# Optimization experiments

Hardware: AMD Instinct MI355X
Metric: run time of the kernel (lower is better)

Reference implementation:

```python
"""One inference step (1 trunk layer) of a hybrid decoder: parallel RetNet retention + S5 diagonal SSM branches,
Griffin-style sigmoid-gated merge, sandwich RMSNorm. The same weights serve a prompt group and a sample group.

Inputs:
  x_prompt    (BATCH, SEQ, D_MODEL)          new sequences, positions 0..SEQ-1
  x_sample    (DEC_BATCH, DEC_SEQ, D_MODEL)  new tokens at positions PAST_LEN..PAST_LEN+DEC_SEQ-1
  state_ret   (DEPTH, DEC_BATCH, RET_HEADS, RET_DK, RET_DV)  retention recurrent state
  state_s5_re (DEPTH, DEC_BATCH, S5_GROUPS, S5_P)            S5 complex state, real part
  state_s5_im (DEPTH, DEC_BATCH, S5_GROUPS, S5_P)            S5 complex state, imaginary part
  weights (leading DEPTH axis).
Output tuple:
  (y_prompt (BATCH,SEQ,D_MODEL), y_sample (DEC_BATCH,DEC_SEQ,D_MODEL),
   ret_prompt (DEPTH,BATCH,H,DK,DV), s5_re_prompt (DEPTH,BATCH,G,P), s5_im_prompt (DEPTH,BATCH,G,P),
   ret_sample (DEPTH,DEC_BATCH,H,DK,DV), s5_re_sample (DEPTH,DEC_BATCH,G,P), s5_im_sample (DEPTH,DEC_BATCH,G,P))
"""
import math
import jax, jax.numpy as jnp
from jax import lax
import numpy as np

D_MODEL = 2048
BATCH = 4
SEQ = 2048
DEPTH = 1
DEC_BATCH = 128
DEC_SEQ = 1
PAST_LEN = 16384

RET_WIDTH = 1024
RET_HEADS = 8
RET_DK = RET_WIDTH // RET_HEADS
RET_DV = RET_WIDTH // RET_HEADS
RET_CHUNK = 128
ROPE_BASE = 10000.0
S5_WIDTH = 1024
S5_GROUP = 16
S5_GROUPS = S5_WIDTH // S5_GROUP
S5_P = 64
S5_CHUNK = 128
DT_MIN = 1e-3
DT_MAX = 1e-1
EPS = 1e-6
IN_COLS = 4 * RET_WIDTH + 2 * S5_WIDTH + 2 * D_MODEL


F32 = jnp.float32


def rmsnorm(x, g):
    xf = x.astype(F32)
    y = xf * lax.rsqrt(jnp.mean(xf * xf, axis=-1, keepdims=True) + EPS) * g.astype(F32)
    return y.astype(x.dtype)


def rope(x, pos):
    half = x.shape[-1] // 2
    inv = ROPE_BASE ** (-jnp.arange(half, dtype=F32) / half)
    ang = pos.astype(F32)[:, None] * inv[None, :]
    cos = jnp.cos(ang)[None, :, None, :]
    sin = jnp.sin(ang)[None, :, None, :]
    x1, x2 = x[..., :half], x[..., half:]
    return jnp.concatenate([x1 * cos - x2 * sin, x1 * sin + x2 * cos], axis=-1)


def ret_log_gamma():
    return jnp.log(1.0 - 2.0 ** (-5.0 - jnp.arange(RET_HEADS, dtype=F32)))


def retention_chunk(q, k, v, s0, lg):
    c = q.shape[2]
    idx = jnp.arange(c, dtype=F32)
    diff = idx[:, None] - idx[None, :]
    mask = jnp.where(diff[None] >= 0, jnp.exp(jnp.maximum(diff, 0.0)[None] * lg[:, None, None]), 0.0)
    scores = jnp.einsum('bhqd,bhkd->bhqk', q, k) * mask[None]
    inner = jnp.einsum('bhqk,bhkv->bhqv', scores, v)
    q_dec = q * jnp.exp((idx[None, :] + 1.0) * lg[:, None])[None, :, :, None]
    cross = jnp.einsum('bhqd,bhdv->bhqv', q_dec, s0)
    k_dec = k * jnp.exp((c - 1.0 - idx[None, :]) * lg[:, None])[None, :, :, None]
    s_new = jnp.exp(c * lg)[None, :, None, None] * s0 + jnp.einsum('bhkd,bhkv->bhdv', k_dec, v)
    return inner + cross, s_new


def retention(q, k, v, pos, s0):
    bn, L, _ = q.shape
    q = rope(q.reshape(bn, L, RET_HEADS, RET_DK).astype(F32), pos)
    k = rope(k.reshape(bn, L, RET_HEADS, RET_DK).astype(F32), pos) * (RET_DK ** -0.5)
    v = v.reshape(bn, L, RET_HEADS, RET_DV).astype(F32)
    lg = ret_log_gamma()
    c = RET_CHUNK if L % RET_CHUNK == 0 else L
    nc = L // c

    def to_chunks(t):
        return t.reshape(bn, nc, c, RET_HEADS, t.shape[-1]).transpose(1, 0, 3, 2, 4)

    def step(s, qkv):
        qc, kc, vc = qkv
        o, s = retention_chunk(qc, kc, vc, s, lg)
        return s, o

    s_fin, o = lax.scan(step, s0.astype(F32), (to_chunks(q), to_chunks(k), to_chunks(v)))
    o = o.transpose(1, 0, 3, 2, 4).reshape(bn, L, RET_HEADS, RET_DV)
    mu = jnp.mean(o, axis=-1, keepdims=True)
    var = jnp.mean(jnp.square(o - mu), axis=-1, keepdims=True)
    o = (o - mu) * lax.rsqrt(var + EPS)
    return o.reshape(bn, L, RET_WIDTH), s_fin


def s5_combine(e1, e2):
    a1r, a1i, b1r, b1i = e1
    a2r, a2i, b2r, b2i = e2
    ar = a1r * a2r - a1i * a2i
    ai = a1r * a2i + a1i * a2r
    br = a2r * b1r - a2i * b1i + b2r
    bi = a2r * b1i + a2i * b1r + b2i
    return ar, ai, br, bi


def s5(u, x0r, x0i, lam_re, lam_im, log_dt, b_re, b_im, c_re, c_im, d_skip, w_glu, b_glu):
    bn, L, _ = u.shape
    u = u.reshape(bn, L, S5_GROUPS, S5_GROUP).astype(F32)
    lr, li = lam_re.astype(F32), lam_im.astype(F32)
    dt = jnp.exp(log_dt.astype(F32))[:, None]
    mag = jnp.exp(lr * dt)
    abar_r = mag * jnp.cos(li * dt)
    abar_i = mag * jnp.sin(li * dt)
    nr, ni = abar_r - 1.0, abar_i
    den = lr * lr + li * li
    coef_r = (nr * lr + ni * li) / den
    coef_i = (ni * lr - nr * li) / den
    br, bi = b_re.astype(F32), b_im.astype(F32)
    bbar_r = coef_r[:, :, None] * br - coef_i[:, :, None] * bi
    bbar_i = coef_r[:, :, None] * bi + coef_i[:, :, None] * br
    cr, ci = c_re.astype(F32), c_im.astype(F32)
    dsk = d_skip.astype(F32)
    c = S5_CHUNK if L % S5_CHUNK == 0 else L
    nc = L // c
    uc = u.reshape(bn, nc, c, S5_GROUPS, S5_GROUP).transpose(1, 0, 2, 3, 4)

    def step(carry, u_c):
        xr0, xi0 = carry
        bur = jnp.einsum('gpn,bcgn->bcgp', bbar_r, u_c)
        bui = jnp.einsum('gpn,bcgn->bcgp', bbar_i, u_c)
        ar = jnp.broadcast_to(abar_r, bur.shape)
        ai = jnp.broadcast_to(abar_i, bur.shape)
        A_r, A_i, X_r, X_i = lax.associative_scan(s5_combine, (ar, ai, bur, bui), axis=1)
        xr = X_r + A_r * xr0[:, None] - A_i * xi0[:, None]
        xi = X_i + A_r * xi0[:, None] + A_i * xr0[:, None]
        y = (jnp.einsum('gnp,bcgp->bcgn', cr, xr) - jnp.einsum('gnp,bcgp->bcgn', ci, xi)
             + dsk[None, None] * u_c)
        return (xr[:, -1], xi[:, -1]), y

    (sr, si), y = lax.scan(step, (x0r.astype(F32), x0i.astype(F32)), uc)
    y = y.transpose(1, 0, 2, 3, 4).reshape(bn, L, S5_WIDTH)
    y = jax.nn.gelu(y)
    y = y * jax.nn.sigmoid(y @ w_glu.astype(F32) + b_glu.astype(F32))
    return y, sr, si


def layer(x, pos, s_ret, s_re, s_im, g_pre, w_in, w_pa, w_pb, w_out, g_post,
          lam_re, lam_im, log_dt, b_re, b_im, c_re, c_im, d_skip, w_glu, b_glu):
    h = rmsnorm(x, g_pre)
    proj = h @ w_in
    splits = np.cumsum([RET_WIDTH, RET_WIDTH, RET_WIDTH, RET_WIDTH, S5_WIDTH, S5_WIDTH, D_MODEL]).tolist()
    q, k, v, za, ub, zb, ga, gb = jnp.split(proj, splits, axis=-1)
    ya, s_ret_new = retention(q, k, v, pos, s_ret)
    ya = (ya * jax.nn.silu(za.astype(F32))).astype(x.dtype) @ w_pa
    yb, s_re_new, s_im_new = s5(ub, s_re, s_im, lam_re, lam_im, log_dt, b_re, b_im, c_re, c_im, d_skip, w_glu, b_glu)
    yb = (yb * jax.nn.silu(zb.astype(F32))).astype(x.dtype) @ w_pb
    merged = jax.nn.sigmoid(ga) * ya + jax.nn.sigmoid(gb) * yb
    out = merged @ w_out
    return x + rmsnorm(out, g_post), s_ret_new, s_re_new, s_im_new


def setup_inputs(seed: int = 0) -> dict:
    key = jax.random.key(seed)
    ks = jax.random.split(key, 24)
    nrm = jax.random.normal
    n = jnp.arange(S5_P, dtype=F32)
    return {
        'x_prompt': nrm(ks[0], (BATCH, SEQ, D_MODEL), F32),
        'x_sample': nrm(ks[1], (DEC_BATCH, DEC_SEQ, D_MODEL), F32),
        'state_ret': 0.5 * nrm(ks[2], (DEPTH, DEC_BATCH, RET_HEADS, RET_DK, RET_DV), F32),
        'state_s5_re': 0.1 * nrm(ks[3], (DEPTH, DEC_BATCH, S5_GROUPS, S5_P), F32),
        'state_s5_im': 0.1 * nrm(ks[4], (DEPTH, DEC_BATCH, S5_GROUPS, S5_P), F32),
        'g_pre': 1.0 + 0.05 * nrm(ks[5], (DEPTH, D_MODEL), F32),
        'w_in': nrm(ks[6], (DEPTH, D_MODEL, IN_COLS), F32) * D_MODEL ** -0.5,
        'w_pa': nrm(ks[7], (DEPTH, RET_WIDTH, D_MODEL), F32) * RET_WIDTH ** -0.5,
        'w_pb': nrm(ks[8], (DEPTH, S5_WIDTH, D_MODEL), F32) * S5_WIDTH ** -0.5,
        'w_out': nrm(ks[9], (DEPTH, D_MODEL, D_MODEL), F32) * D_MODEL ** -0.5,
        'g_post': 1.0 + 0.05 * nrm(ks[10], (DEPTH, D_MODEL), F32),
        's5_lam_re': -0.5 + 0.01 * nrm(ks[11], (DEPTH, S5_GROUPS, S5_P), F32),
        's5_lam_im': math.pi * n + 0.01 * nrm(ks[12], (DEPTH, S5_GROUPS, S5_P), F32),
        's5_log_dt': jax.random.uniform(ks[13], (DEPTH, S5_GROUPS), F32, math.log(DT_MIN), math.log(DT_MAX)),
        's5_b_re': nrm(ks[14], (DEPTH, S5_GROUPS, S5_P, S5_GROUP), F32) * (2 * S5_GROUP) ** -0.5,
        's5_b_im': nrm(ks[15], (DEPTH, S5_GROUPS, S5_P, S5_GROUP), F32) * (2 * S5_GROUP) ** -0.5,
        's5_c_re': nrm(ks[16], (DEPTH, S5_GROUPS, S5_GROUP, S5_P), F32) * S5_P ** -0.5,
        's5_c_im': nrm(ks[17], (DEPTH, S5_GROUPS, S5_GROUP, S5_P), F32) * S5_P ** -0.5,
        's5_d': nrm(ks[18], (DEPTH, S5_GROUPS, S5_GROUP), F32),
        's5_w_glu': nrm(ks[19], (DEPTH, S5_WIDTH, S5_WIDTH), F32) * S5_WIDTH ** -0.5,
        's5_b_glu': 0.01 * nrm(ks[20], (DEPTH, S5_WIDTH), F32),
    }


def reference(x_prompt, x_sample, state_ret, state_s5_re, state_s5_im, g_pre, w_in, w_pa, w_pb, w_out, g_post,
              s5_lam_re, s5_lam_im, s5_log_dt, s5_b_re, s5_b_im, s5_c_re, s5_c_im, s5_d, s5_w_glu, s5_b_glu):
    bp, lp, _ = x_prompt.shape
    ds = x_sample.shape[1]
    pos_p = jnp.arange(lp, dtype=jnp.int32)
    pos_s = PAST_LEN + jnp.arange(ds, dtype=jnp.int32)
    hp, hs = x_prompt, x_sample
    rp, rep, imp, rs, res, ims = [], [], [], [], [], []
    for l in range(DEPTH):
        w = (g_pre[l], w_in[l], w_pa[l], w_pb[l], w_out[l], g_post[l], s5_lam_re[l], s5_lam_im[l], s5_log_dt[l],
             s5_b_re[l], s5_b_im[l], s5_c_re[l], s5_c_im[l], s5_d[l], s5_w_glu[l], s5_b_glu[l])
        zr = jnp.zeros((bp, RET_HEADS, RET_DK, RET_DV), F32)
        zs = jnp.zeros((bp, S5_GROUPS, S5_P), F32)
        hp, a, b, c = layer(hp, pos_p, zr, zs, zs, *w)
        rp.append(a); rep.append(b); imp.append(c)
        hs, a, b, c = layer(hs, pos_s, state_ret[l], state_s5_re[l], state_s5_im[l], *w)
        rs.append(a); res.append(b); ims.append(c)
    return (hp, hs, jnp.stack(rp), jnp.stack(rep), jnp.stack(imp), jnp.stack(rs), jnp.stack(res), jnp.stack(ims))
```

## Files before the change

### kernel.hip

```cpp
#include <hip/hip_runtime.h>
#include <cstdio>
#include <cstdint>

#ifndef MK_N_LAUNCHES
#define MK_N_LAUNCHES 1
#endif
#ifndef PROBE_SEQ
#define PROBE_SEQ 0, 1, 2, 3, 4, 5, 6
#endif
#ifndef REP_PHASE
#define REP_PHASE -1
#endif

namespace pg8 {
#define PG8_LAS __attribute__((address_space(3)))
typedef unsigned short bf16_t;
typedef short bf16x8 __attribute__((ext_vector_type(8)));
typedef float f32x4 __attribute__((ext_vector_type(4)));
typedef float f32x2 __attribute__((ext_vector_type(2)));
typedef unsigned u32x4 __attribute__((ext_vector_type(4)));
typedef unsigned u32x2 __attribute__((ext_vector_type(2)));
constexpr int BM = 256, BK = 64, HALF = 128, HTB = HALF * BK * 2, STAGE_BYTES = 8 * HTB, NXCD = 8, WGM = 8;

__host__ __device__ __forceinline__ int lds_byte(int r, int c) { const int st = (r >> 4) * 2 + (c >> 5), rr = r & 15, cc = c & 31, ob = rr * 64 + cc * 2; return st * 1024 + (ob ^ (((ob >> 9) & 1) << 5)); }
__host__ __device__ __forceinline__ void stage_rc(int b, int& R, int& C) { const int st = b / 1024, sb = b % 1024, swz = sb ^ (((sb >> 9) & 1) << 5); R = (st >> 1) * 16 + swz / 64; C = (st & 1) * 32 + (swz % 64) / 2; }
__host__ __device__ __forceinline__ int perm32(int rho) { const int n = rho >> 4, i = rho & 15; return 8 * (i >> 2) + 4 * n + (i & 3); }

struct Unit { int pm, pn, z; };
struct Gemm { const bf16_t* A0; const bf16_t* B0; const bf16_t* A1; const bf16_t* B1; int K; };

struct StaticOrder {
    int nM, nN, nwg, G, c;
    __host__ __device__ void init(int M, int N, int G_, int c_) { nM = M / BM; nN = N / BM; nwg = nM * nN; G = G_; c = c_; }
    __host__ __device__ bool next(int i, Unit& u) const {
        const long L = (long)i * G + c; if (L >= nwg) return false;
        int wgid = (int)L; { const int q = nwg / NXCD, r = nwg % NXCD, xcd = wgid % NXCD, off = wgid / NXCD; wgid = (xcd < r ? xcd * (q + 1) : r * (q + 1) + (xcd - r) * q) + off; }
        const int nig = WGM * nN, gid = wgid / nig, fm = gid * WGM, gsz = (nM - fm) < WGM ? (nM - fm) : WGM;
        u.pm = fm + ((wgid % nig) % gsz); u.pn = (wgid % nig) / gsz; u.z = 0; return true;
    }
    __host__ __device__ int kofs(const Unit&, int) const { return 0; }
    __host__ __device__ int ktiles(const Unit&, int K) const { return K / BK; }
};
struct ProjOrder {
    StaticOrder so; int G, c;
    __host__ __device__ void init(int M, int N, int G_, int c_) { so.init(M, N, G_, c_); G = G_; c = c_; }
    __host__ __device__ bool next(int i, Unit& u) const {
        const long L = (long)i * G + c;
        if (L < so.nwg) return so.next(i, u);
        const int si = (int)(L - so.nwg); if (si >= 4 * so.nN) return false;
        u.pm = so.nM; u.pn = si % so.nN; u.z = 1 + si / so.nN; return true;
    }
    __host__ __device__ int kofs(const Unit& u, int) const { return u.z ? (u.z - 1) * 512 : 0; }
    __host__ __device__ int ktiles(const Unit& u, int K) const { return u.z ? 512 / BK : K / BK; }
};
struct PairOrder {
    int nM, nN, ntile, G, c;
    __host__ __device__ void init(int M, int N, int G_, int c_) { nM = M / BM; nN = N / BM; ntile = nM * nN; G = G_; c = c_; }
    __host__ __device__ bool next(int i, Unit& u) const {
        const long T = (long)(i >> 1) * G + c; if (T >= ntile) return false;
        u.pm = (int)(T % nM); u.pn = (int)(T / nM); u.z = i & 1; return true;
    }
    __host__ __device__ int kofs(const Unit&, int) const { return 0; }
    __host__ __device__ int ktiles(const Unit&, int K) const { return K / BK; }
};

__device__ __forceinline__ unsigned cvt_pk_bf16(float lo, float hi) { unsigned r; asm volatile("v_cvt_pk_bf16_f32 %0, %1, %2" : "=v"(r) : "v"(lo), "v"(hi)); return r; }
__device__ __forceinline__ float bf_lo(unsigned w) { return __uint_as_float(w << 16); }
__device__ __forceinline__ float bf_hi(unsigned w) { return __uint_as_float(w & 0xffff0000u); }
__device__ __forceinline__ float sigmoidf_(float x) { return __builtin_amdgcn_rcpf(1.0f + __expf(-x)); }

template <class Epi, class Sched, bool ALIGN_EPI = false, bool SP2 = false>
__device__ __forceinline__ void gemm_phase(PG8_LAS unsigned char* lds, const Gemm g, const Sched& S, const Epi& E) {
    const int tid = threadIdx.x, wid = __builtin_amdgcn_readfirstlane(tid >> 6), lane = tid & 63, wr = wid >> 2, wc = wid & 3, fr = lane & 15, fq = lane >> 4;
    const int K = g.K;
    unsigned voffA[2], voffB[2];
#pragma unroll
    for (int i = 0; i < 2; ++i) { int R, C; stage_rc(tid * 16 + i * 8192, R, C); const int Rb = Epi::PERM ? ((R & ~31) + perm32(R & 31)) : R;
        voffA[i] = (unsigned)(R * K + C) * 2u; voffB[i] = (unsigned)(Rb * K + C) * 2u; }
    const size_t kstep = (size_t)(BK * 2);
    const size_t hstep = (size_t)HALF * K * 2;
    const size_t tstep = 2 * hstep;
    const unsigned ldsw = (unsigned)wid * 1024u;
    const int aoff = lds_byte(wr * 64 + fr, fq * 8), boff = lds_byte(wc * 32 + fr, fq * 8);
#define PG8_SA(b, h) (((b) * 2 + (h)) * HTB)
#define PG8_SB(b, h) ((4 + (b) * 2 + (h)) * HTB)
#define PG8_STAGE(bufoff, gbase, voff) do { _Pragma("unroll") for (int _i = 0; _i < 2; ++_i) \
        __builtin_amdgcn_global_load_lds((const unsigned*)((const char*)(gbase) + (voff)[_i]), (PG8_LAS unsigned*)(lds + (bufoff) + ldsw + _i * 8192), 16, 0, 0); } while (0)
#define PG8_LDA(dst, b, h) do { _Pragma("unroll") for (int m = 0; m < 4; ++m) _Pragma("unroll") for (int k = 0; k < 2; ++k) dst[m][k] = *(const PG8_LAS bf16x8*)(lds + PG8_SA(b, h) + aoff + m * 2048 + k * 1024); } while (0)
#define PG8_LDB(dst, b, h) do { _Pragma("unroll") for (int n = 0; n < 2; ++n) _Pragma("unroll") for (int k = 0; k < 2; ++k) dst[n][k] = *(const PG8_LAS bf16x8*)(lds + PG8_SB(b, h) + boff + n * 2048 + k * 1024); } while (0)
#define PG8_MMA(ai, bj, At, Bt) do { __builtin_amdgcn_s_setprio(1); _Pragma("unroll") for (int m = 0; m < 4; ++m) _Pragma("unroll") for (int n = 0; n < 2; ++n) _Pragma("unroll") for (int k = 0; k < 2; ++k) \
        acc[ai][bj][m][n] = __builtin_amdgcn_mfma_f32_16x16x32_bf16(Bt[n][k], At[m][k], acc[ai][bj][m][n], 0, 0, 0); __builtin_amdgcn_s_setprio(0); } while (0)
#define PG8_WAIT_V(n) asm volatile("s_waitcnt vmcnt(" #n ")" ::: "memory")
#define PG8_WAIT_L(n) asm volatile("s_waitcnt lgkmcnt(" #n ")" ::: "memory")
#define PG8_BAR __builtin_amdgcn_s_barrier()
#define PG8_SCHED __builtin_amdgcn_sched_barrier(0)
#define PG8_PA(u) ((const char*)(((u).z && g.A1) ? g.A1 : g.A0) + (size_t)(u).pm * tstep + (size_t)S.kofs(u, K) * 2)
#define PG8_PB(u) ((const char*)(((u).z && g.B1) ? g.B1 : g.B0) + (size_t)(u).pn * tstep + (size_t)S.kofs(u, K) * 2)
    Unit cur, nxt; int ui = 0;
    if (!S.next(0, cur)) return;
    f32x4 acc[2][2][4][2];
#pragma unroll
    for (int a = 0; a < 2; ++a)
#pragma unroll
        for (int b = 0; b < 2; ++b)
#pragma unroll
            for (int m = 0; m < 4; ++m)
#pragma unroll
                for (int n = 0; n < 2; ++n) acc[a][b][m][n] = (f32x4){0.f, 0.f, 0.f, 0.f};
    bf16x8 At[4][2], B0[2][2], B1[2][2];
    const char* cA = PG8_PA(cur); const char* cB = PG8_PB(cur);
    if constexpr (SP2) {
        PG8_STAGE(PG8_SB(0, 0), cB, voffB); PG8_STAGE(PG8_SB(0, 1), cB + hstep, voffB); PG8_STAGE(PG8_SA(0, 0), cA, voffA); PG8_STAGE(PG8_SA(0, 1), cA + hstep, voffA);
        if (wr == 1) PG8_BAR;
        PG8_WAIT_V(2); PG8_BAR;
        PG8_STAGE(PG8_SB(1, 0), cB + kstep, voffB); PG8_STAGE(PG8_SA(1, 0), cA + kstep, voffA); PG8_STAGE(PG8_SB(1, 1), cB + hstep + kstep, voffB);
        PG8_WAIT_V(6); PG8_BAR;
    } else {
        PG8_STAGE(PG8_SB(0, 0), cB, voffB); PG8_STAGE(PG8_SA(0, 0), cA, voffA); PG8_STAGE(PG8_SB(0, 1), cB + hstep, voffB); PG8_STAGE(PG8_SA(0, 1), cA + hstep, voffA);
        if (wr == 1) PG8_BAR;
        PG8_WAIT_V(4); PG8_BAR;
        PG8_STAGE(PG8_SB(1, 0), cB + kstep, voffB); PG8_STAGE(PG8_SA(1, 0), cA + kstep, voffA); PG8_STAGE(PG8_SB(1, 1), cB + hstep + kstep, voffB);
        PG8_WAIT_V(6); PG8_BAR;
    }
    for (;;) {
        const bool has_next = S.next(ui + 1, nxt);
        const char* nA = has_next ? PG8_PA(nxt) : cA; const char* nB = has_next ? PG8_PB(nxt) : cB;
        const int nt = S.ktiles(cur, K);
        for (int t = 0; t < nt; t += 2) {
            if constexpr (Epi::MIDHOOK) { if (t == nt / 2) E.mid(acc, cur, wr, wc, fr, fq); }
            const bool last = (t == nt - 2);
            const char* a1 = cA + (size_t)(t + 1) * kstep;
            const char* a2 = last ? nA : cA + (size_t)(t + 2) * kstep; const char* b2 = last ? nB : cB + (size_t)(t + 2) * kstep;
            const char* a3 = a2 + kstep; const char* b3 = b2 + kstep;
            if constexpr (SP2) {
            PG8_LDB(B0, 0, 0); PG8_LDB(B1, 0, 1); PG8_SCHED; PG8_LDA(At, 0, 0); PG8_STAGE(PG8_SA(1, 1), a1 + hstep, voffA);
            PG8_WAIT_V(8); PG8_WAIT_L(0); PG8_BAR; PG8_MMA(0, 0, At, B0); PG8_MMA(0, 1, At, B1); PG8_BAR; PG8_SCHED;
            PG8_LDA(At, 0, 1); PG8_STAGE(PG8_SB(0, 0), b2, voffB); PG8_STAGE(PG8_SB(0, 1), b2 + hstep, voffB); PG8_STAGE(PG8_SA(0, 0), a2, voffA);
            PG8_WAIT_V(8); PG8_WAIT_L(0); PG8_BAR; PG8_MMA(1, 0, At, B0); PG8_MMA(1, 1, At, B1); PG8_BAR; PG8_SCHED;
            PG8_LDB(B0, 1, 0); PG8_LDB(B1, 1, 1); PG8_SCHED; PG8_LDA(At, 1, 0); PG8_STAGE(PG8_SA(0, 1), a2 + hstep, voffA);
            PG8_WAIT_V(8); PG8_WAIT_L(0); PG8_BAR; PG8_MMA(0, 0, At, B0); PG8_MMA(0, 1, At, B1); PG8_BAR; PG8_SCHED;
            PG8_LDA(At, 1, 1); PG8_STAGE(PG8_SB(1, 0), b3, voffB); PG8_STAGE(PG8_SB(1, 1), b3 + hstep, voffB); PG8_STAGE(PG8_SA(1, 0), a3, voffA);
            PG8_WAIT_V(8); PG8_WAIT_L(0); PG8_BAR; PG8_MMA(1, 0, At, B0); PG8_MMA(1, 1, At, B1); PG8_BAR; PG8_SCHED;
            } else {
            PG8_LDB(B0, 0, 0); PG8_SCHED; PG8_LDA(At, 0, 0); PG8_STAGE(PG8_SA(1, 1), a1 + hstep, voffA);
            PG8_WAIT_L(8); PG8_BAR; PG8_WAIT_L(0); PG8_MMA(0, 0, At, B0); PG8_BAR; PG8_SCHED;
            PG8_LDB(B1, 0, 1); PG8_STAGE(PG8_SB(0, 0), b2, voffB);
            PG8_BAR; PG8_WAIT_L(0); PG8_MMA(0, 1, At, B1); PG8_BAR;
            PG8_LDA(At, 0, 1); PG8_STAGE(PG8_SA(0, 0), a2, voffA);
            PG8_BAR; PG8_WAIT_L(0); PG8_MMA(1, 0, At, B0); PG8_BAR; PG8_SCHED;
            PG8_STAGE(PG8_SB(0, 1), b2 + hstep, voffB);
            PG8_WAIT_V(6); PG8_BAR; PG8_MMA(1, 1, At, B1); PG8_BAR;
            PG8_LDB(B0, 1, 0); PG8_SCHED; PG8_LDA(At, 1, 0); PG8_STAGE(PG8_SA(0, 1), a2 + hstep, voffA);
            PG8_WAIT_L(8); PG8_BAR; PG8_WAIT_L(0); PG8_MMA(0, 0, At, B0); PG8_BAR; PG8_SCHED;
            PG8_LDB(B1, 1, 1); PG8_STAGE(PG8_SB(1, 0), b3, voffB);
            PG8_BAR; PG8_WAIT_L(0); PG8_MMA(0, 1, At, B1); PG8_BAR;
            PG8_LDA(At, 1, 1); PG8_STAGE(PG8_SA(1, 0), a3, voffA);
            PG8_BAR; PG8_WAIT_L(0); PG8_MMA(1, 0, At, B0); PG8_BAR; PG8_SCHED;
            PG8_STAGE(PG8_SB(1, 1), b3 + hstep, voffB);
            PG8_WAIT_V(6); PG8_BAR; PG8_MMA(1, 1, At, B1); PG8_BAR;
            }
        }
        if constexpr (ALIGN_EPI) { if (wr == 0) PG8_BAR; }
        if constexpr (!Epi::AFTER_DRAIN) E(acc, cur, wr, wc, fr, fq);
        if (!has_next) break;
#pragma unroll
        for (int a = 0; a < 2; ++a)
#pragma unroll
            for (int b = 0; b < 2; ++b)
#pragma unroll
                for (int m = 0; m < 4; ++m)
#pragma unroll
                    for (int n = 0; n < 2; ++n) acc[a][b][m][n] = (f32x4){0.f, 0.f, 0.f, 0.f};
        cur = nxt; cA = nA; cB = nB; ++ui;
        if constexpr (ALIGN_EPI) { if (wr == 1) PG8_BAR; }
    }
    PG8_WAIT_V(0);
    __builtin_amdgcn_s_waitcnt(0x0F70);
    if constexpr (!ALIGN_EPI) { if (wr == 0) PG8_BAR; }
    PG8_BAR;
    if constexpr (Epi::AFTER_DRAIN) E.fused(acc, cur, wr, wc, fr, fq, lds, wid, lane);
#undef PG8_SA
#undef PG8_SB
#undef PG8_STAGE
#undef PG8_LDA
#undef PG8_LDB
#undef PG8_MMA
#undef PG8_WAIT_V
#undef PG8_WAIT_L
#undef PG8_BAR
#undef PG8_SCHED
#undef PG8_PA
#undef PG8_PB
}
}

constexpr int NWAVES = 8, NTHR = NWAVES * 64;
constexpr int DM = 2048, SEQ = 2048, NBATCH = 4, MP = NBATCH * SEQ, MS = 128, MV = MP + MS, MPAD = 8448;
constexpr int RW = 1024, NH = 8, DK = 128, SW = 1024, SG = 64, SP = 64, SN = 16;
constexpr int INC = 10240;
constexpr int POS_S = 16384;
constexpr float EPSF = 1e-6f;
constexpr int N_PHASES = 7;

constexpr size_t O_YP = 0, O_YS = O_YP + (size_t)MP * DM, O_RP = O_YS + (size_t)MS * DM, O_REP = O_RP + (size_t)NBATCH * NH * DK * DK,
                 O_IMP = O_REP + (size_t)NBATCH * SG * SP, O_RS = O_IMP + (size_t)NBATCH * SG * SP, O_RES = O_RS + (size_t)MS * NH * DK * DK,
                 O_IMS = O_RES + (size_t)MS * SG * SP, O_END = O_IMS + (size_t)MS * SG * SP;
static_assert(O_END == 35422208, "output size");

constexpr size_t MiB = 1u << 20;
constexpr size_t WS_CTL = 0, CTL_ZERO_BYTES = 64 * 1024;
constexpr size_t WS_WIN = 1 * MiB;
constexpr size_t WS_WPA = WS_WIN + 40 * MiB;
constexpr size_t WS_WPB = WS_WPA + 4 * MiB;
constexpr size_t WS_WOUT = WS_WPB + 4 * MiB;
constexpr size_t WS_WGLU = WS_WOUT + 8 * MiB;
constexpr size_t WS_TAB = WS_WGLU + 2 * MiB;
constexpr size_t ACT1 = (size_t)MPAD * 1024 * 2;
constexpr size_t WS_H = WS_TAB + 2 * MiB;
constexpr size_t WS_Q = WS_H + 2 * ACT1, WS_K = WS_Q + ACT1, WS_V = WS_K + ACT1, WS_ZA = WS_V + ACT1, WS_UB = WS_ZA + ACT1, WS_ZB = WS_UB + ACT1;
constexpr size_t WS_GA = WS_ZB + ACT1, WS_GB = WS_GA + 2 * ACT1, WS_END = WS_GB + 2 * ACT1;
constexpr size_t WS_G8A = WS_GA, WS_G8B = WS_GA + 16 * MiB;
constexpr size_t WS_GAS = WS_GA + 40 * MiB, WS_GBS = WS_GAS + 1 * MiB;
constexpr size_t WS_AAB = WS_H;
constexpr size_t WS_Y = WS_GA + 44 * MiB;
constexpr size_t WS_MRG = WS_K;
constexpr size_t WS_OUT = WS_GA;
constexpr size_t WS_PS = WS_END;
constexpr size_t PS_SLAB = (size_t)MS * INC;
constexpr size_t WS_XS = WS_PS + 4 * PS_SLAB * 4;
constexpr size_t WS_XS2 = WS_XS + (size_t)MP * 8 * 4;
constexpr size_t WS_END2 = WS_XS2 + (size_t)MS * 128 * 4;
static_assert(WS_END2 <= 300 * MiB, "ws map");
constexpr size_t TB_COS = 0, TB_SIN = TB_COS + 2049 * 64 * 4, TB_AR = TB_SIN + 2049 * 64 * 4, TB_AI = TB_AR + 64 * 64 * 4,
                 TB_BR = TB_AI + 64 * 64 * 4, TB_BI = TB_BR + 64 * 64 * 16 * 4, TB_END = TB_BI + 64 * 64 * 16 * 4;
static_assert(TB_END <= 2 * MiB && (TB_SIN % 16) == 0 && (TB_AR % 16) == 0, "tables");

constexpr int CW_TMO = 0;
constexpr int CW_SEAM = 16384;
constexpr int CW_BAR = 4096;

constexpr int RING_BYTES = 131072, LDSCTL_OFF = RING_BYTES, MISC_OFF = LDSCTL_OFF + 320, LDS_BYTES = 147456;

#define GAS __attribute__((address_space(1)))
#define LAS __attribute__((address_space(3)))
typedef unsigned short bf16;
typedef unsigned v4u __attribute__((ext_vector_type(4)));
typedef unsigned v2u __attribute__((ext_vector_type(2)));
typedef float f32x4 __attribute__((ext_vector_type(4)));
typedef GAS unsigned gu32;
#define RLX_AGENT __ATOMIC_RELAXED, __HIP_MEMORY_SCOPE_AGENT
#define LDS_WAIT() asm volatile("s_waitcnt lgkmcnt(0)" ::: "memory")
#define VM_WAIT() asm volatile("s_waitcnt vmcnt(0)" ::: "memory")
__device__ __forceinline__ unsigned f2bf(float f) { unsigned u = __builtin_bit_cast(unsigned, f); return (u + 0x7fffu + ((u >> 16) & 1u)) >> 16; }
__device__ __forceinline__ unsigned pk2(float lo, float hi) { return f2bf(lo) | (f2bf(hi) << 16); }
__device__ __forceinline__ float bf2f(bf16 v) { return __uint_as_float((unsigned)v << 16); }

#define XB_TMO      128
#define XB_XCNT(j)  (256  + 64 * (j))
#define XB_XSUB(j)  (1280 + 64 * (j))
#define XB_XGEN(j)  (2304 + 64 * (j))
#define XB_TOP      3328
#define XB_TOPGEN   3392
#define XCD_BAR_WORDS 3456
#define XB_SPIN_CAP (1u << 20)
__device__ __forceinline__ unsigned xb_ld(unsigned* p)              { return __hip_atomic_load(p, __ATOMIC_RELAXED, __HIP_MEMORY_SCOPE_AGENT); }
__device__ __forceinline__ unsigned xb_add(unsigned* p, unsigned v) { return __hip_atomic_fetch_add(p, v, __ATOMIC_RELAXED, __HIP_MEMORY_SCOPE_AGENT); }
__device__ __forceinline__ unsigned xb_xcc_id() { return (unsigned)__builtin_amdgcn_s_getreg((3 << 11) | 20) & 0xFu; }
#define XB_SPIN(cond, bar) do { unsigned _sp = 0; while (cond) { __builtin_amdgcn_s_sleep(1); \
    if ((++_sp & 255u) == 0u) { if (xb_ld(&(bar)[XB_TMO])) break; if (_sp > XB_SPIN_CAP) { atomicAdd(&(bar)[XB_TMO], 1u); break; } } } } while (0)
struct XcdBarrier { unsigned* bar; unsigned x; volatile LAS unsigned* st; };
__device__ __forceinline__ XcdBarrier xcd_barrier_post(unsigned* bar, volatile LAS unsigned* st) {
    XcdBarrier b; b.bar = bar; b.x = xb_xcc_id(); b.st = st;
    if (threadIdx.x == 0) (void)xb_add(&bar[XB_XCNT(b.x)], 1u);
    return b;
}
__device__ __forceinline__ void xcd_barrier_complete(unsigned* bar, unsigned x, unsigned& nloc, unsigned& nx) {
    const unsigned G = gridDim.x * gridDim.y * gridDim.z;
    unsigned sum, cnt, mine, sp = 0u;
    for (;;) {
        sum = 0u; cnt = 0u; mine = 0u;
#pragma unroll
        for (unsigned j = 0; j < 16; ++j) { const unsigned c = xb_ld(&bar[XB_XCNT(j)]); sum += c; cnt += (c > 0u) ? 1u : 0u; mine = (j == x) ? c : mine; }
        if (sum == G) break;
        __builtin_amdgcn_s_sleep(1);
        if ((++sp & 255u) == 0u) { if (xb_ld(&bar[XB_TMO])) break; if (sp > XB_SPIN_CAP) { atomicAdd(&bar[XB_TMO], 1u); break; } }
    }
    nloc = mine > 0u ? mine : 1u; nx = cnt > 0u ? cnt : 1u;
}
__device__ __forceinline__ void xcd_barrier(const XcdBarrier& b) {
    asm volatile("s_waitcnt vmcnt(0)" ::: "memory");
    __syncthreads();
    if (threadIdx.x == 0) {
        unsigned* bar = b.bar;
        __builtin_amdgcn_s_waitcnt(0);
        unsigned nloc = b.st[0], nx = b.st[1];
        if (nloc == 0u) { xcd_barrier_complete(bar, b.x, nloc, nx); b.st[0] = nloc; b.st[1] = nx; }
        const unsigned old = xb_add(&bar[XB_XSUB(b.x)], 1u);
        const unsigned gen = old / nloc;
        if (old + 1u == (gen + 1u) * nloc) {
            __builtin_amdgcn_fence(__ATOMIC_RELEASE, "agent");
            asm volatile("s_waitcnt vmcnt(0)" ::: "memory");
            const unsigned og = xb_add(&bar[XB_TOP], 1u);
            const unsigned tg = og / nx;
            if (og + 1u == (tg + 1u) * nx) xb_add(&bar[XB_TOPGEN], 1u);
            else XB_SPIN(xb_ld(&bar[XB_TOPGEN]) == tg, bar);
            __builtin_amdgcn_fence(__ATOMIC_ACQUIRE, "agent");
            xb_add(&bar[XB_XGEN(b.x)], 1u);
            asm volatile("s_waitcnt vmcnt(0)" ::: "memory");
        } else {
            XB_SPIN(xb_ld(&bar[XB_XGEN(b.x)]) == gen, bar);
            __builtin_amdgcn_fence(__ATOMIC_ACQUIRE, "agent");
            asm volatile("s_waitcnt vmcnt(0)" ::: "memory");
        }
    }
    __syncthreads();
}

struct Args { const float* in[21]; float* out; unsigned char* ws; int ph_lo, ph_hi, li, pad; };
struct Frame {
    LAS unsigned char* lds;
    volatile LAS unsigned* MISC;
    int tid, lane, wave, vcu, G;
    float* out; unsigned char* ws;
};
#define FIN(i) (args.in[i])
template <int CTRL, int RMASK> __device__ __forceinline__ float dpp_f(float v) { return __builtin_bit_cast(float, __builtin_amdgcn_update_dpp(0, __builtin_bit_cast(int, v), CTRL, RMASK, 0xF, false)); }
__device__ __forceinline__ float wave_sum(float v) {
    v += dpp_f<0xB1, 0xF>(v);
    v += dpp_f<0x4E, 0xF>(v);
    v += dpp_f<0x141, 0xF>(v);
    v += dpp_f<0x140, 0xF>(v);
    v += dpp_f<0x142, 0xA>(v);
    v += dpp_f<0x143, 0xC>(v);
    return __builtin_bit_cast(float, __builtin_amdgcn_readlane(__builtin_bit_cast(int, v), 63));
}
__device__ __forceinline__ float gelu_tanh(float x) {
    const float u = 0.7978845608028654f * (x + 0.044715f * x * x * x);
    const float e = __expf(2.0f * u);
    const float th = 1.0f - 2.0f * __builtin_amdgcn_rcpf(e + 1.0f);
    return 0.5f * x * (1.0f + th);
}
__device__ __forceinline__ float sigmoidf_(float x) { return __builtin_amdgcn_rcpf(1.0f + __expf(-x)); }

__device__ __forceinline__ int win_rowmap(int n) {
    if (n >= 2048) return n;
    const int head = n >> 7, d = n & 127, nn = d >> 6, dd = d & 63, wc = dd >> 4, fq = (dd >> 2) & 3, j = dd & 3;
    return head * 128 + 32 * wc + 8 * fq + 4 * nn + j;
}
__device__ __forceinline__ void p0_tr_load(float (&wv)[32], const float* W, int N, int item, int lane) {
    const int nblk = N / 32, kb = item / nblk, nb = item % nblk, k0 = 64 * kb, n0 = 32 * nb;
#pragma unroll
    for (int i = 0; i < 32; ++i) wv[i] = __builtin_nontemporal_load(W + (size_t)(k0 + 2 * i + (lane >> 5)) * N + n0 + (lane & 31));
}
template <bool MAPQ>
__device__ __forceinline__ void p0_tr_finish(const float (&wv)[32], int K, int N, bf16* WT, LAS float* scr, int item, int lane, int kofs = 0) {
    const int nblk = N / 32, kb = item / nblk, nb = item % nblk, k0 = 64 * kb, n0 = 32 * nb;
#pragma unroll
    for (int i = 0; i < 32; ++i) scr[(2 * i + (lane >> 5)) * 33 + (lane & 31)] = wv[i];
    LDS_WAIT(); asm volatile("" ::: "memory");
    const int c = lane & 7;
#pragma unroll
    for (int j = 0; j < 4; ++j) { const int n = (lane >> 3) + 8 * j; const LAS float* s = scr + (8 * c) * 33 + n;
        v4u o; o.x = pk2(s[0 * 33], s[1 * 33]); o.y = pk2(s[2 * 33], s[3 * 33]); o.z = pk2(s[4 * 33], s[5 * 33]); o.w = pk2(s[6 * 33], s[7 * 33]);
        const int drow = MAPQ ? win_rowmap(n0 + n) : (n0 + n);
        *(GAS v4u*)(WT + (size_t)drow * K + kofs + k0 + 8 * c) = o; }
    LDS_WAIT(); asm volatile("" ::: "memory");
}
template <bool MAPQ>
__device__ __forceinline__ void p0_transpose_item(const float* W, int K, int N, bf16* WT, LAS float* scr, int item, int lane, int kofs = 0) {
    float wv[32]; p0_tr_load(wv, W, N, item, lane); p0_tr_finish<MAPQ>(wv, K, N, WT, scr, item, lane, kofs);
}
__device__ __forceinline__ void rms_row_load(f32x4 (&v)[8], const float* xrow, int lane) {
    const GAS f32x4* xr = (const GAS f32x4*)xrow + lane;
#pragma unroll
    for (int j = 0; j < 8; ++j) v[j] = __builtin_nontemporal_load(xr + 64 * j);
}
__device__ __forceinline__ void rms_row_finish(const f32x4 (&v)[8], const float* g, bf16* orow, int lane) {
    const GAS f32x4* gr = (const GAS f32x4*)g + lane; float s = 0.f;
#pragma unroll
    for (int j = 0; j < 8; ++j) s += (v[j].x * v[j].x + v[j].y * v[j].y) + (v[j].z * v[j].z + v[j].w * v[j].w);
    const float rstd = 1.0f / sqrtf(wave_sum(s) * (1.f / DM) + EPSF);
    GAS unsigned long long* o8 = (GAS unsigned long long*)orow + lane;
#pragma unroll
    for (int j = 0; j < 8; ++j) { const f32x4 gg = gr[64 * j];
        o8[64 * j] = (unsigned long long)pk2(v[j].x * rstd * gg.x, v[j].y * rstd * gg.y) | ((unsigned long long)pk2(v[j].z * rstd * gg.z, v[j].w * rstd * gg.w) << 32); }
}
__device__ __forceinline__ void p0_prologue(Frame& F, const Args& args) {
    LAS float* scr = (LAS float*)(F.lds + F.wave * 16384);
    const int gw = F.vcu * NWAVES + F.wave, NGW = F.G * NWAVES;
    constexpr int I_IN = (DM / 64) * (INC / 32), I_PA = (RW / 64) * (DM / 32), I_PB = I_PA, I_OUT = (DM / 64) * (DM / 32), I_GLU = (SW / 64) * (SW / 32);
    constexpr int NITEMS = I_IN + I_PA + I_PB + I_OUT + I_GLU;
    bf16* WinT = (bf16*)(F.ws + WS_WIN); bf16* WgluT = (bf16*)(F.ws + WS_WGLU);
    (void)NITEMS;
    { float wa[32], wb[32]; int it = gw;
      if (it < I_IN) p0_tr_load(wa, args.in[6], INC, it, F.lane);
      for (; it < I_IN; it += NGW) {
          const bool hasn = it + NGW < I_IN;
          if (hasn) p0_tr_load(wb, args.in[6], INC, it + NGW, F.lane);
          p0_tr_finish<true>(wa, DM, INC, WinT, scr, it, F.lane);
          if (hasn) {
#pragma unroll
              for (int i = 0; i < 32; ++i) wa[i] = wb[i]; }
      } }
    for (int it = gw; it < I_GLU; it += NGW) p0_transpose_item<false>(args.in[19], SW, SW, WgluT, scr, it, F.lane);
    bf16* H = (bf16*)(F.ws + WS_H);
    { f32x4 ra[8], rb[8]; int m = gw;
#define XROW(mm) ((mm) < MP ? args.in[0] + (size_t)(mm) * DM : args.in[1] + (size_t)((mm) - MP) * DM)
      if (m < MV) rms_row_load(ra, XROW(m), F.lane);
      for (; m < MV; m += NGW) {
          const bool hasn = m + NGW < MV;
          if (hasn) rms_row_load(rb, XROW(m + NGW), F.lane);
          rms_row_finish(ra, args.in[5], H + (size_t)m * DM, F.lane);
          if (hasn) {
#pragma unroll
              for (int j = 0; j < 8; ++j) ra[j] = rb[j]; }
      }
#undef XROW
    }
    for (int m = MV + gw; m < MPAD; m += NGW) { GAS unsigned long long* o8 = (GAS unsigned long long*)(H + (size_t)m * DM) + F.lane;
#pragma unroll
        for (int j = 0; j < 8; ++j) o8[64 * j] = 0ull; }
    const int gt = F.vcu * NTHR + F.tid, NGT = F.G * NTHR;
    float* tcos = (float*)(F.ws + WS_TAB + TB_COS); float* tsin = (float*)(F.ws + WS_TAB + TB_SIN);
    for (int i = gt; i < 2049 * 64; i += NGT) {
        const int pi = i >> 6, d = i & 63; const double pos = (pi == 2048) ? (double)POS_S : (double)pi;
        const double inv = exp((double)d * (-9.210340371976184 / 64.0)), ang = pos * inv;
        const double red = ang - 6.283185307179586476925 * rint(ang * 0.15915494309189533577);
        float sn, cs; sincosf((float)red, &sn, &cs);
        tcos[i] = cs; tsin[i] = sn;
    }
    float* tar = (float*)(F.ws + WS_TAB + TB_AR); float* tai = (float*)(F.ws + WS_TAB + TB_AI);
    float* tbr = (float*)(F.ws + WS_TAB + TB_BR); float* tbi = (float*)(F.ws + WS_TAB + TB_BI);
    for (int i = (F.tid < 16 ? F.vcu * 16 + F.tid : SG * SP); i < SG * SP; i += F.G * 16) {
        const int g = i >> 6;
        const double lr = (double)args.in[11][i], li = (double)args.in[12][i], dt = exp((double)args.in[13][g]);
        const double ang = li * dt, red = ang - 6.283185307179586476925 * rint(ang * 0.15915494309189533577);
        float sn, cs; sincosf((float)red, &sn, &cs);
        const double mag = exp(lr * dt), ar = mag * (double)cs, ai = mag * (double)sn;
        const double nr = ar - 1.0, ni = ai, den = lr * lr + li * li;
        const double cr = (nr * lr + ni * li) / den, ci = (ni * lr - nr * li) / den;
        tar[i] = (float)ar; tai[i] = (float)ai;
        for (int n = 0; n < SN; ++n) { const double br = (double)args.in[14][i * SN + n], bi = (double)args.in[15][i * SN + n];
            tbr[i * SN + n] = (float)(cr * br - ci * bi); tbi[i * SN + n] = (float)(cr * bi + ci * br); }
    }
}

__device__ __forceinline__ void p1_convert_rest(Frame& F, const Args& args, int idx, int nidle) {
    LAS float* scr = (LAS float*)(F.lds + F.wave * 16384);
    constexpr int I_PA = (RW / 64) * (DM / 32), I_PB = I_PA, I_OUT = (DM / 64) * (DM / 32);
    bf16* WpT = (bf16*)(F.ws + WS_WPA); bf16* WoutT = (bf16*)(F.ws + WS_WOUT);
    for (int it = idx * NWAVES + F.wave; it < I_PA + I_PB + I_OUT; it += nidle * NWAVES) {
        int r = it;
        if (r < I_PA) { p0_transpose_item<false>(args.in[7], 2 * RW, DM, WpT, scr, r, F.lane, 0); continue; } r -= I_PA;
        if (r < I_PB) { p0_transpose_item<false>(args.in[8], 2 * RW, DM, WpT, scr, r, F.lane, RW); continue; } r -= I_PB;
        p0_transpose_item<false>(args.in[9], DM, DM, WoutT, scr, r, F.lane);
    }
}
using pg8::Unit; using pg8::cvt_pk_bf16; using pg8::bf_lo; using pg8::bf_hi;
struct EpiProj {
    static constexpr bool MIDHOOK = false, AFTER_DRAIN = false, PERM = true;
    bf16 *Q, *K, *V, *ZA, *UB, *ZB, *GA, *GB; const float* tcos; const float* tsin; float* PS;
    __device__ __forceinline__ void operator()(const f32x4 (&acc)[2][2][4][2], const Unit& u, int wr, int wc, int fr, int fq) const {
        asm volatile("" : "+v"(fr), "+v"(fq));
        const int row0 = u.pm * 256 + wr * 64 + fr;
        const int seg = u.pn >> 2;
        if (u.z) {
            float* slab = PS + (size_t)(u.z - 1) * PS_SLAB + (size_t)(wr * 64 + fr) * INC + u.pn * 256 + wc * 32 + 8 * fq;
#pragma unroll
            for (int m = 0; m < 4; ++m)
#pragma unroll
                for (int bj = 0; bj < 2; ++bj) { *(f32x4*)(slab + (size_t)m * 16 * INC + bj * 128) = acc[0][bj][m][0]; *(f32x4*)(slab + (size_t)m * 16 * INC + bj * 128 + 4) = acc[0][bj][m][1]; }
            return;
        }
        if (seg < 2) {
            bf16* base = seg == 0 ? Q : K;
            const int head0 = (u.pn & 3) * 2, d0 = 16 * wc + 4 * fq;
            float lgh[2];
#pragma unroll
            for (int bj = 0; bj < 2; ++bj) lgh[bj] = seg == 0 ? 0.f : log2f(1.0f - exp2f(-5.0f - (float)(head0 + bj)));
            f32x4 csq[2][4], snq[2][4];
#pragma unroll
            for (int ai = 0; ai < 2; ++ai)
#pragma unroll
                for (int m = 0; m < 4; ++m) { const int row = row0 + ai * 128 + m * 16; const int pi = row < MP ? (row & (SEQ - 1)) : 2048;
                    csq[ai][m] = *(const f32x4*)(tcos + pi * 64 + d0); snq[ai][m] = *(const f32x4*)(tsin + pi * 64 + d0); }
#pragma unroll
            for (int ai = 0; ai < 2; ++ai)
#pragma unroll
                for (int m = 0; m < 4; ++m) {
                    const int row = row0 + ai * 128 + m * 16;
                    const float sl1 = row < MP ? (float)((row & 127) + 1) : 1.0f;
                    const f32x4 cs = csq[ai][m], sn = snq[ai][m];
#pragma unroll
                    for (int bj = 0; bj < 2; ++bj) {
                        const float sc = seg == 0 ? 1.0f : 0.08838834764831845f * exp2f(-sl1 * lgh[bj]);
                        const f32x4 x1 = acc[ai][bj][m][0], x2 = acc[ai][bj][m][1];
                        const f32x4 o1 = (x1 * cs - x2 * sn) * sc, o2 = (x1 * sn + x2 * cs) * sc;
                        bf16* p = base + (size_t)row * RW + (head0 + bj) * 128 + d0;
                        v2u w1, w2; w1.x = cvt_pk_bf16(o1[0], o1[1]); w1.y = cvt_pk_bf16(o1[2], o1[3]); w2.x = cvt_pk_bf16(o2[0], o2[1]); w2.y = cvt_pk_bf16(o2[2], o2[3]);
                        *(v2u*)p = w1; *(v2u*)(p + 64) = w2;
                    }
                }
        } else {
            const int sb = seg < 6 ? seg : (seg & ~1);
            bf16* base = (bf16*)((unsigned char*)Q + (size_t)sb * ACT1);
            const int ldc = seg < 6 ? 1024 : 2048, colt = (u.pn - 4 * sb) * 256;
            const int act = seg >= 6 ? 2 : ((seg == 3 || seg == 5) ? 1 : 0);
            const int col0 = colt + wc * 32 + 8 * fq;
            if (seg >= 6) {
                unsigned char* gt = (unsigned char*)Q + (WS_G8A - WS_Q) + (seg >= 8 ? (WS_G8B - WS_G8A) : 0) + (size_t)(u.pm * 8 + ((u.pn - 24) & 7)) * 65536 + (size_t)(((wr * 4 + wc) * 64) + fq * 16 + fr) * 8;
#pragma unroll
                for (int ai = 0; ai < 2; ++ai)
#pragma unroll
                    for (int m = 0; m < 4; ++m)
#pragma unroll
                        for (int bj = 0; bj < 2; ++bj) { const f32x4 v0 = acc[ai][bj][m][0], v1 = acc[ai][bj][m][1]; unsigned q[8];
#pragma unroll
                            for (int e = 0; e < 4; ++e) { q[e] = (unsigned)(sigmoidf_(v0[e]) * 255.0f + 0.5f); q[4 + e] = (unsigned)(sigmoidf_(v1[e]) * 255.0f + 0.5f); }
                            v2u w; w.x = q[0] | (q[1] << 8) | (q[2] << 16) | (q[3] << 24); w.y = q[4] | (q[5] << 8) | (q[6] << 16) | (q[7] << 24);
                            *(v2u*)(gt + (size_t)((ai * 4 + m) * 2 + bj) * 4096) = w; }
                return;
            }
#pragma unroll
            for (int ai = 0; ai < 2; ++ai)
#pragma unroll
                for (int m = 0; m < 4; ++m) { bf16* rowp = base + (size_t)(row0 + ai * 128 + m * 16) * ldc + col0;
#pragma unroll
                    for (int bj = 0; bj < 2; ++bj) { f32x4 v0 = acc[ai][bj][m][0], v1 = acc[ai][bj][m][1];
                        if (act != 0) {
#pragma unroll
                            for (int e = 0; e < 4; ++e) { const float s0 = sigmoidf_(v0[e]), s1 = sigmoidf_(v1[e]); v0[e] = act == 1 ? v0[e] * s0 : s0; v1[e] = act == 1 ? v1[e] * s1 : s1; }
                        }
                        v4u w; w.x = cvt_pk_bf16(v0[0], v0[1]); w.y = cvt_pk_bf16(v0[2], v0[3]); w.z = cvt_pk_bf16(v1[0], v1[1]); w.w = cvt_pk_bf16(v1[2], v1[3]);
                        if (seg == 4) {
                            const int col = col0 + bj * 128, g = col >> 4, half = (col >> 3) & 1;
                            *(v4u*)(base + ((size_t)g * MPAD + (row0 + ai * 128 + m * 16)) * 16 + 8 * half) = w;
                        } else *(v4u*)(rowp + bj * 128) = w; } }
        }
    }
};
struct EpiGlu {
    static constexpr bool MIDHOOK = false, AFTER_DRAIN = false, PERM = true;
    const bf16* Y; const bf16* ZB; bf16* AB; const float* bias;
    __device__ __forceinline__ void operator()(const f32x4 (&acc)[2][2][4][2], const Unit& u, int wr, int wc, int fr, int fq) const {
        const int row0 = u.pm * 256 + wr * 64 + fr, col0 = u.pn * 256 + wc * 32 + 8 * fq;
        f32x4 bq[2][2];
#pragma unroll
        for (int bj = 0; bj < 2; ++bj) { bq[bj][0] = *(const f32x4*)(bias + col0 + bj * 128); bq[bj][1] = *(const f32x4*)(bias + col0 + bj * 128 + 4); }
#pragma unroll
        for (int ai = 0; ai < 2; ++ai) {
            v4u yq[4][2], zq[4][2];
#pragma unroll
            for (int m = 0; m < 4; ++m)
#pragma unroll
                for (int bj = 0; bj < 2; ++bj) { const size_t off = (size_t)(row0 + ai * 128 + m * 16) * SW + col0 + bj * 128; yq[m][bj] = *(const v4u*)(Y + off); zq[m][bj] = *(const v4u*)(ZB + off); }
#pragma unroll
            for (int m = 0; m < 4; ++m)
#pragma unroll
                for (int bj = 0; bj < 2; ++bj) { const size_t off = (size_t)(row0 + ai * 128 + m * 16) * SW + col0 + bj * 128;
                    const v4u yv = yq[m][bj], zv = zq[m][bj];
                    const f32x4 g0 = acc[ai][bj][m][0] + bq[bj][0], g1 = acc[ai][bj][m][1] + bq[bj][1];
                    float o[8];
                    o[0] = bf_lo(yv.x) * sigmoidf_(g0[0]) * bf_lo(zv.x); o[1] = bf_hi(yv.x) * sigmoidf_(g0[1]) * bf_hi(zv.x);
                    o[2] = bf_lo(yv.y) * sigmoidf_(g0[2]) * bf_lo(zv.y); o[3] = bf_hi(yv.y) * sigmoidf_(g0[3]) * bf_hi(zv.y);
                    o[4] = bf_lo(yv.z) * sigmoidf_(g1[0]) * bf_lo(zv.z); o[5] = bf_hi(yv.z) * sigmoidf_(g1[1]) * bf_hi(zv.z);
                    o[6] = bf_lo(yv.w) * sigmoidf_(g1[2]) * bf_lo(zv.w); o[7] = bf_hi(yv.w) * sigmoidf_(g1[3]) * bf_hi(zv.w);
                    v4u w; w.x = cvt_pk_bf16(o[0], o[1]); w.y = cvt_pk_bf16(o[2], o[3]); w.z = cvt_pk_bf16(o[4], o[5]); w.w = cvt_pk_bf16(o[6], o[7]);
                    *(v4u*)(AB + (size_t)(row0 + ai * 128 + m * 16) * (2 * SW) + SW + col0 + bj * 128) = w; }
        }
    }
};
struct EpiMerge {
    static constexpr bool MIDHOOK = true, AFTER_DRAIN = false, PERM = true;
    const unsigned char* G8A; const unsigned char* G8B; bf16* MRG;
    __device__ __forceinline__ void mid(f32x4 (&acc)[2][2][4][2], const Unit& u, int wr, int wc, int fr, int fq) const {
        asm volatile("" : "+v"(fr), "+v"(fq));
        const size_t toff = (size_t)(u.pm * 8 + u.pn) * 65536 + (size_t)(((wr * 4 + wc) * 64) + fq * 16 + fr) * 8;
#pragma unroll
        for (int ai = 0; ai < 2; ++ai) {
            v2u ga[4][2], gb[4][2];
#pragma unroll
            for (int m = 0; m < 4; ++m)
#pragma unroll
                for (int bj = 0; bj < 2; ++bj) { ga[m][bj] = *(const v2u*)(G8A + toff + (size_t)((ai * 4 + m) * 2 + bj) * 4096); gb[m][bj] = *(const v2u*)(G8B + toff + (size_t)((ai * 4 + m) * 2 + bj) * 4096); }
#pragma unroll
            for (int m = 0; m < 4; ++m)
#pragma unroll
                for (int bj = 0; bj < 2; ++bj)
#pragma unroll
                    for (int e = 0; e < 4; ++e) {
                        const unsigned a0 = (ga[m][bj].x >> (8 * e)) & 255u, a1 = (ga[m][bj].y >> (8 * e)) & 255u, b0 = (gb[m][bj].x >> (8 * e)) & 255u, b1 = (gb[m][bj].y >> (8 * e)) & 255u;
                        acc[ai][bj][m][0][e] *= (float)a0 * __builtin_amdgcn_rcpf((float)(b0 ? b0 : 1u));
                        acc[ai][bj][m][1][e] *= (float)a1 * __builtin_amdgcn_rcpf((float)(b1 ? b1 : 1u)); }
        }
    }
    __device__ __forceinline__ void operator()(const f32x4 (&acc)[2][2][4][2], const Unit& u, int wr, int wc, int fr, int fq) const {
        asm volatile("" : "+v"(fr), "+v"(fq));
        const int row0 = u.pm * 256 + wr * 64 + fr, col0 = u.pn * 256 + wc * 32 + 8 * fq;
        const size_t toff = (size_t)(u.pm * 8 + u.pn) * 65536 + (size_t)(((wr * 4 + wc) * 64) + fq * 16 + fr) * 8;
        v2u gb[2][4][2];
#pragma unroll
        for (int ai = 0; ai < 2; ++ai)
#pragma unroll
            for (int m = 0; m < 4; ++m)
#pragma unroll
                for (int bj = 0; bj < 2; ++bj) gb[ai][m][bj] = *(const v2u*)(G8B + toff + (size_t)((ai * 4 + m) * 2 + bj) * 4096);
        const float k255 = 1.0f / 255.0f;
#pragma unroll
        for (int ai = 0; ai < 2; ++ai)
#pragma unroll
            for (int m = 0; m < 4; ++m)
#pragma unroll
                for (int bj = 0; bj < 2; ++bj) { float o[8];
#pragma unroll
                    for (int e = 0; e < 4; ++e) { const unsigned b0 = (gb[ai][m][bj].x >> (8 * e)) & 255u, b1 = (gb[ai][m][bj].y >> (8 * e)) & 255u;
                        o[e] = acc[ai][bj][m][0][e] * ((float)(b0 ? b0 : 1u) * k255); o[4 + e] = acc[ai][bj][m][1][e] * ((float)(b1 ? b1 : 1u) * k255); }
                    v4u w; w.x = cvt_pk_bf16(o[0], o[1]); w.y = cvt_pk_bf16(o[2], o[3]); w.z = cvt_pk_bf16(o[4], o[5]); w.w = cvt_pk_bf16(o[6], o[7]);
                    *(v4u*)(MRG + (size_t)(row0 + ai * 128 + m * 16) * DM + col0 + bj * 128) = w; }
    }
};
struct EpiOutBf16 {
    static constexpr bool MIDHOOK = false, AFTER_DRAIN = false, PERM = true;
    bf16* C; int ldc;
    __device__ __forceinline__ void operator()(const f32x4 (&acc)[2][2][4][2], const Unit& u, int wr, int wc, int fr, int fq) const {
        const int row0 = u.pm * 256 + wr * 64 + fr, col0 = u.pn * 256 + wc * 32 + 8 * fq;
#pragma unroll
        for (int ai = 0; ai < 2; ++ai)
#pragma unroll
            for (int m = 0; m < 4; ++m) { bf16* rowp = C + (size_t)(row0 + ai * 128 + m * 16) * ldc + col0;
#pragma unroll
                for (int bj = 0; bj < 2; ++bj) { const f32x4 v0 = acc[ai][bj][m][0], v1 = acc[ai][bj][m][1];
                    v4u w; w.x = cvt_pk_bf16(v0[0], v0[1]); w.y = cvt_pk_bf16(v0[2], v0[3]); w.z = cvt_pk_bf16(v1[0], v1[1]); w.w = cvt_pk_bf16(v1[2], v1[3]);
                    *(v4u*)(rowp + bj * 128) = w; } }
    }
};

typedef float f32x16 __attribute__((ext_vector_type(16)));
typedef float f32x2v __attribute__((ext_vector_type(2)));
typedef short bf16x8 __attribute__((ext_vector_type(8)));
typedef short s16x4 __attribute__((ext_vector_type(4)));
typedef __bf16 bf16x2_t __attribute__((ext_vector_type(2)));
#define MFMA32(a, b, c) __builtin_amdgcn_mfma_f32_32x32x16_bf16((a), (b), (c), 0, 0, 0)
#define MFMA16(a, b, c) __builtin_amdgcn_mfma_f32_16x16x32_bf16((a), (b), (c), 0, 0, 0)
__device__ __forceinline__ unsigned cvtpk(float lo, float hi) { f32x2v v = {lo, hi}; bf16x2_t b = __builtin_convertvector(v, bf16x2_t); return __builtin_bit_cast(unsigned, b); }
__device__ __forceinline__ v2u pk4(const f32x4 v) { v2u w; w.x = cvtpk(v[0], v[1]); w.y = cvtpk(v[2], v[3]); return w; }
__device__ __forceinline__ s16x4 lds_tr(LAS unsigned char* p) { return __builtin_bit_cast(s16x4, __builtin_amdgcn_ds_read_tr16_b64_v4i16((LAS s16x4*)p)); }
__device__ __forceinline__ bf16x8 cat8(s16x4 lo, s16x4 hi) { return (bf16x8){lo[0], lo[1], lo[2], lo[3], hi[0], hi[1], hi[2], hi[3]}; }
__device__ __forceinline__ bf16x8 pack8(const f32x16& x, int s) {
    v4u p; p.x = cvtpk(x[8 * s], x[8 * s + 1]); p.y = cvtpk(x[8 * s + 2], x[8 * s + 3]); p.z = cvtpk(x[8 * s + 4], x[8 * s + 5]); p.w = cvtpk(x[8 * s + 6], x[8 * s + 7]);
    return __builtin_bit_cast(bf16x8, p);
}
__device__ __forceinline__ void glds16(const void* g, LAS unsigned char* l) { __builtin_amdgcn_global_load_lds((const unsigned*)g, (LAS unsigned*)l, 16, 0, 0); }
__device__ __forceinline__ void glds16_asm(const void* gsrc, unsigned lds_dst) { unsigned keep;
    asm volatile("s_mov_b32 %0, m0\n\ts_mov_b32 m0, %2\n\ts_nop 0\n\tglobal_load_lds_dwordx4 %1, off\n\ts_mov_b32 m0, %0" : "=&s"(keep) : "v"(gsrc), "s"(lds_dst) : "memory"); }
__device__ __forceinline__ unsigned swz16(unsigned row) { return ((row & 3u) << 2) | ((row >> 2) & 3u); }
__device__ __forceinline__ unsigned off_b(unsigned row, unsigned ch) { return 256u * row + 16u * (ch ^ swz16(row)); }

__device__ __forceinline__ int launder(int x) { asm volatile("" : "+v"(x)); return x; }
constexpr int RT_STAT = RING_BYTES + 1024;
__device__ __forceinline__ void ret_stage(LAS unsigned char* buf, const bf16* KSg, const bf16* Vg, size_t tok0, int hcol, int wave, int lane) {
#pragma unroll
    for (int i = 0; i < 2; ++i) {
        const unsigned slot = (unsigned)(wave * 64 + lane + 512 * i), row = slot >> 4, cp = slot & 15u, ch = cp ^ swz16(row);
        const size_t go = (tok0 + row) * RW + hcol + ch * 8;
        const unsigned dst = (unsigned)(size_t)buf + (unsigned)((wave * 64 + 512 * i) * 16);
        glds16_asm(KSg + go, (unsigned)__builtin_amdgcn_readfirstlane((int)dst));
        glds16_asm(Vg + go, (unsigned)__builtin_amdgcn_readfirstlane((int)(dst + 16384u)));
    }
}
template <bool KROW> __device__ __forceinline__ unsigned tr_base(int lane, unsigned c, unsigned t) {
    const unsigned h = lane >> 5, blk = (lane >> 4) & 1, q = (lane & 15) >> 2, p = lane & 3;
    const unsigned rowl = KROW ? (8 * t + 4 * h + q) : (8 * h + 4 * t + q), sw = (q << 2) | (KROW ? (2 * t + h) : (2 * h + t));
    return 256u * rowl + 16u * ((4 * c + 2 * blk + (p >> 1)) ^ sw) + 8u * (p & 1);
}
__device__ __forceinline__ void ret_state_update(f32x16 (&accS)[2], LAS unsigned char* buf, const unsigned (&ba)[2], const unsigned (&bb)[2][2]) {
#pragma unroll
    for (int ks = 0; ks < 4; ++ks) {
        const bf16x8 A = cat8(lds_tr(buf + ba[0] + 4096 * ks), lds_tr(buf + ba[1] + 4096 * ks));
#pragma unroll
        for (int e2 = 0; e2 < 2; ++e2) {
            const bf16x8 B = cat8(lds_tr(buf + 16384 + bb[e2][0] + 4096 * ks), lds_tr(buf + 16384 + bb[e2][1] + 4096 * ks));
            accS[e2] = MFMA32(A, B, accS[e2]); }
    }
}
__device__ __forceinline__ void ret_unit(Frame& F, int b, int hd, int j, bool primed, int nj) {
    LAS unsigned char* lds = F.lds;
    const bf16* Qg = (const bf16*)(F.ws + WS_Q); const bf16* KSg = (const bf16*)(F.ws + WS_K); const bf16* Vg = (const bf16*)(F.ws + WS_V);
    const int w = F.wave; int lane = launder(F.lane); int h = lane >> 5, r = lane & 31;
    const int hi2 = w >> 1, eh = w & 1;
    const float lg2 = log2f(1.0f - exp2f(-5.0f - (float)hd)), g128 = exp2f(128.0f * lg2);
    const size_t tokb = (size_t)b * SEQ; const int hcol = hd * DK;
    f32x16 accS[2], accO[2];
#pragma unroll
    for (int i = 0; i < 16; ++i) { accS[0][i] = 0.f; accS[1][i] = 0.f; accO[0][i] = 0.f; accO[1][i] = 0.f; }
    bf16x8 qf[8]; v2u zq[2][4];
    { const bf16* qrow = Qg + (tokb + 128 * (size_t)j + 32 * hi2 + r) * RW + hcol + 4 * h;
#pragma unroll
      for (int ks = 0; ks < 8; ++ks) { const v2u lo = *(const v2u*)(qrow + 16 * ks), hi = *(const v2u*)(qrow + 16 * ks + 8); v4u t; t.x = lo.x; t.y = lo.y; t.z = hi.x; t.w = hi.y; qf[ks] = __builtin_bit_cast(bf16x8, t); }
      const bf16* zrow = (const bf16*)(F.ws + WS_ZA) + (tokb + 128 * (size_t)j + 32 * hi2 + r) * RW + hcol + 4 * h;
#pragma unroll
      for (int e2 = 0; e2 < 2; ++e2)
#pragma unroll
        for (int g4 = 0; g4 < 4; ++g4) zq[e2][g4] = *(const v2u*)(zrow + 32 * (2 * eh + e2) + 8 * g4); }
    unsigned ba[2], bb[2][2];
#pragma unroll
    for (int t = 0; t < 2; ++t) { ba[t] = tr_base<false>(lane, hi2, t); bb[0][t] = tr_base<false>(lane, 2 * eh, t); bb[1][t] = tr_base<false>(lane, 2 * eh + 1, t); }
    const int nprev = 2 * j, NS = nprev + 2;
#define RT_SLOT(n) (lds + (((n) & 3) << 15))
    if (!primed) {
        ret_stage(RT_SLOT(0), KSg, Vg, tokb, hcol, w, lane);
        ret_stage(RT_SLOT(1), KSg, Vg, tokb + 64, hcol, w, lane);
        if (NS > 2) ret_stage(RT_SLOT(2), KSg, Vg, tokb + 128, hcol, w, lane);
    }
    if (NS > 2) asm volatile("s_waitcnt vmcnt(8)" ::: "memory"); else asm volatile("s_waitcnt vmcnt(0)" ::: "memory");
    __builtin_amdgcn_s_barrier(); asm volatile("" ::: "memory");
    for (int n = 0; n < nprev; ++n) {
        const bool more = n + 3 < NS;
        if (more) ret_stage(RT_SLOT(n + 3), KSg, Vg, tokb + 64 * (size_t)(n + 3), hcol, w, lane);
        ret_state_update(accS, RT_SLOT(n), ba, bb);
        if (n & 1) { accS[0] = accS[0] * g128; accS[1] = accS[1] * g128; }
        if (more) asm volatile("s_waitcnt vmcnt(8) lgkmcnt(0)" ::: "memory"); else asm volatile("s_waitcnt vmcnt(0) lgkmcnt(0)" ::: "memory");
        __builtin_amdgcn_s_barrier(); asm volatile("" ::: "memory");
    }
    LAS unsigned char* sx = RT_SLOT(nprev + 2);
    lane = launder(F.lane); h = lane >> 5; r = lane & 31;
#pragma unroll
    for (int e2 = 0; e2 < 2; ++e2)
#pragma unroll
        for (int s = 0; s < 2; ++s) *(LAS bf16x8*)(sx + ((hi2 * 4 + 2 * eh + e2) * 2 + s) * 1024 + lane * 16) = pack8(accS[e2], s);
    LDS_WAIT(); __syncthreads();
    const int tt = hi2;
    unsigned rrow, rx, rc[2];
    { const unsigned sw = swz16((unsigned)r); rrow = 256u * r + 8u * h; rx = 32u * (sw >> 1); rc[0] = 16u * (sw & 1); rc[1] = 16u * ((sw & 1) ^ 1); }
    unsigned bv[2][2];
#pragma unroll
    for (int t = 0; t < 2; ++t) { bv[0][t] = tr_base<true>(lane, 2 * eh, t); bv[1][t] = tr_base<true>(lane, 2 * eh + 1, t); }
#pragma unroll
    for (int sg = 0; sg < 2; ++sg) {
        const int n = nprev + sg;
        LAS unsigned char* buf = RT_SLOT(n);
#pragma unroll
        for (int st2 = 0; st2 < 2; ++st2) {
            const int st = 2 * sg + st2;
            if (st <= tt) {
                const unsigned rb = 32 * st2;
                f32x16 X;
#pragma unroll
                for (int i = 0; i < 16; ++i) X[i] = 0.f;
#pragma unroll
                for (int ks = 0; ks < 8; ++ks) {
                    const unsigned ax = rrow + ((32u * ks) ^ rx) + 256u * rb;
                    const v2u lo = *(const LAS v2u*)(buf + ax + rc[0]), hi = *(const LAS v2u*)(buf + ax + rc[1]);
                    v4u t; t.x = lo.x; t.y = lo.y; t.z = hi.x; t.w = hi.y;
                    X = MFMA32(__builtin_bit_cast(bf16x8, t), qf[ks], X);
                }
                if (st == tt) {
#pragma unroll
                    for (int i = 0; i < 16; ++i) { const int srow = (i & 3) + 8 * (i >> 2) + 4 * h; X[i] = srow > r ? 0.f : X[i]; }
                }
#pragma unroll
                for (int s = 0; s < 2; ++s) {
                    const bf16x8 xb = pack8(X, s);
#pragma unroll
                    for (int e2 = 0; e2 < 2; ++e2) {
                        const bf16x8 A = cat8(lds_tr(buf + 16384 + bv[e2][0] + 256 * (rb + 16 * s)), lds_tr(buf + 16384 + bv[e2][1] + 256 * (rb + 16 * s)));
                        accO[e2] = MFMA32(A, xb, accO[e2]); }
                }
            }
        }
        if (sg == 0) {
#pragma unroll
            for (int e2 = 0; e2 < 2; ++e2)
#pragma unroll
                for (int dt = 0; dt < 4; ++dt)
#pragma unroll
                    for (int s = 0; s < 2; ++s) {
                        const bf16x8 A = *(const LAS bf16x8*)(sx + ((dt * 4 + 2 * eh + e2) * 2 + s) * 1024 + lane * 16);
                        accO[e2] = MFMA32(A, qf[2 * dt + s], accO[e2]); }
        }
        if (j == 15) ret_state_update(accS, buf, ba, bb);
    }
#undef RT_SLOT
    if (j == 15) {
        float* So = F.out + O_RP + (size_t)(b * NH + hd) * DK * DK;
#pragma unroll
        for (int e2 = 0; e2 < 2; ++e2)
#pragma unroll
            for (int i = 0; i < 16; ++i) So[(size_t)(32 * hi2 + (i & 3) + 8 * (i >> 2) + 4 * h) * DK + 32 * (2 * eh + e2) + r] = accS[e2][i] * g128;
    }
    lane = launder(F.lane); h = lane >> 5; r = lane & 31;
    if (nj >= 0) {
        __syncthreads();
        ret_stage(lds, KSg, Vg, tokb, hcol, w, lane);
        ret_stage(lds + 32768, KSg, Vg, tokb + 64, hcol, w, lane);
        if (2 * nj + 2 > 2) ret_stage(lds + 65536, KSg, Vg, tokb + 128, hcol, w, lane);
    }
    bf16* AA = (bf16*)(F.ws + WS_AAB);
    const float sc = exp2f((float)(32 * tt + r + 1) * lg2);
    float s1 = 0.f, s2 = 0.f;
#pragma unroll
    for (int e2 = 0; e2 < 2; ++e2)
#pragma unroll
        for (int i = 0; i < 16; ++i) { const float o = accO[e2][i] * sc; accO[e2][i] = o; s1 += o; s2 += o * o; }
    s1 += __shfl_xor(s1, 32); s2 += __shfl_xor(s2, 32);
    LAS f32x2v* stat = (LAS f32x2v*)(lds + RT_STAT);
    if (h == 0) stat[(32 * tt + r) * 2 + eh] = (f32x2v){s1, s2};
    LDS_WAIT(); __syncthreads();
    { const f32x2v a = stat[(32 * tt + r) * 2], c = stat[(32 * tt + r) * 2 + 1];
      const float mean = (a.x + c.x) * (1.0f / 128.0f), var = fmaxf((a.y + c.y) * (1.0f / 128.0f) - mean * mean, 0.f), rstd = 1.0f / sqrtf(var + EPSF);
      const size_t ro = (tokb + 128 * (size_t)j + 32 * tt + r) * (2 * RW) + hcol;
#pragma unroll
      for (int e2 = 0; e2 < 2; ++e2)
#pragma unroll
        for (int g4 = 0; g4 < 4; ++g4) { const int e0 = 32 * (2 * eh + e2) + 8 * g4 + 4 * h;
            const v2u zv = zq[e2][g4];
            const float o0 = (accO[e2][4 * g4] - mean) * rstd * bf_lo(zv.x), o1 = (accO[e2][4 * g4 + 1] - mean) * rstd * bf_hi(zv.x);
            const float o2 = (accO[e2][4 * g4 + 2] - mean) * rstd * bf_lo(zv.y), o3 = (accO[e2][4 * g4 + 3] - mean) * rstd * bf_hi(zv.y);
            v2u wv; wv.x = cvtpk(o0, o1); wv.y = cvtpk(o2, o3); *(v2u*)(AA + ro + e0) = wv; } }
    __syncthreads();
}
__device__ __forceinline__ float ps_sum(const float* PS, int b, int n) {
    const float* p = PS + (size_t)b * INC + n; return (p[0] + p[PS_SLAB]) + (p[2 * PS_SLAB] + p[3 * PS_SLAB]);
}
__device__ __forceinline__ void ret_sample_load(f32x4 (&S)[8], float (&px)[2], const float* S0, const float* PS, int v, int tid) {
    const int cg = tid & 31, rg = tid >> 5, b = v / NH, h = v % NH, d = tid & 127, part = tid >> 7;
#pragma unroll
    for (int i = 0; i < 8; ++i) S[i] = __builtin_nontemporal_load((const f32x4*)(S0 + (size_t)(rg + 16 * i) * DK + 4 * cg));
    if (part < 2) { const int dl = d & 63, c1 = 32 * (dl >> 4) + 8 * ((dl >> 2) & 3) + (dl & 3), nb = part * 1024 + h * 128; px[0] = ps_sum(PS, b, nb + c1); px[1] = ps_sum(PS, b, nb + c1 + 4); }
    else { px[0] = ps_sum(PS, b, part * 1024 + h * 128 + d); px[1] = 0.f; }
}
__device__ __forceinline__ void ret_sample_unit(Frame& F, int b, int h, f32x4 (&S)[8], const float (&px)[2], float* Sout) {
    bf16* AA = (bf16*)(F.ws + WS_AAB);
    float* sq = (float*)(F.lds); float* sk = sq + 128; float* sv = sk + 128; float* sz = sv + 128; float* red = sz + 128; float* stat = red + 16 * 128;
    const int tid = launder(F.tid) & 511, cg = tid & 31, rg = tid >> 5;
    const float gam = 1.0f - exp2f(-5.0f - (float)h);
    const size_t ro = (size_t)(MP + b) * (2 * RW) + h * DK;
    { const int d = tid & 127, part = tid >> 7;
      if (part < 2) { const int dl = d & 63;
          const float x1 = px[0], x2 = px[1];
          const float cs = ((const float*)(F.ws + WS_TAB + TB_COS))[2048 * 64 + dl], sn = ((const float*)(F.ws + WS_TAB + TB_SIN))[2048 * 64 + dl];
          const float o = d < 64 ? x1 * cs - x2 * sn : x1 * sn + x2 * cs;
          if (part == 0) sq[d] = o; else sk[d] = o * (0.08838834764831845f / gam);
      } else { const float x = px[0]; if (part == 2) sv[d] = x; else sz[d] = x * sigmoidf_(x); } }
    __syncthreads();
    const f32x4 vv = *(const f32x4*)(sv + 4 * cg); f32x4 o = (f32x4){0.f, 0.f, 0.f, 0.f};
#pragma unroll
    for (int i = 0; i < 8; ++i) { const float kk = sk[rg + 16 * i], qq = sq[rg + 16 * i]; S[i] = (S[i] + vv * kk) * gam; o += S[i] * qq;
        __builtin_nontemporal_store(S[i], (f32x4*)(Sout + (size_t)(rg + 16 * i) * DK + 4 * cg)); }
    *(f32x4*)(red + rg * 128 + 4 * cg) = o;
    __syncthreads();
    float ov = 0.f;
    if (tid < 128) {
#pragma unroll
        for (int rr = 0; rr < 16; ++rr) ov += red[rr * 128 + tid];
        const float t1 = wave_sum(ov); if (F.lane == 0) stat[F.wave] = t1;
    }
    __syncthreads();
    float dv_ = 0.f;
    if (tid < 128) { const float mu = (stat[0] + stat[1]) * (1.0f / 128.0f); dv_ = ov - mu; const float t2 = wave_sum(dv_ * dv_); if (F.lane == 0) stat[2 + F.wave] = t2; }
    __syncthreads();
    if (tid < 128) { const float var = (stat[2] + stat[3]) * (1.0f / 128.0f); const float on = dv_ * (1.0f / sqrtf(var + EPSF));
        AA[ro + tid] = (bf16)f2bf(on * sz[tid]); }
    __syncthreads();
}
__device__ __forceinline__ void s5_sample_wave(Frame& F, const Args& args, int g, int b0, int bstep) {
    bf16* Y = (bf16*)(F.ws + WS_Y);
    const int p = launder(F.lane) & 63, gp = g * SP + p;
    const float* PSl = (const float*)(F.ws + WS_PS) + (size_t)(p >> 4) * PS_SLAB + 4096 + g * SN + (p & 15);
    float uq[4], xq[4], yq[4];
#pragma unroll
    for (int k = 0; k < 4; ++k) { const int b = b0 + k * bstep; uq[k] = 0.f; xq[k] = 0.f; yq[k] = 0.f;
        if (b < MS) { uq[k] = PSl[(size_t)b * INC]; xq[k] = args.in[3][(size_t)(b * SG + g) * SP + p]; yq[k] = args.in[4][(size_t)(b * SG + g) * SP + p]; } }
    float br[SN], bi[SN], crv[SN], civ[SN];
    { const f32x4* tb = (const f32x4*)((const float*)(F.ws + WS_TAB + TB_BR) + (size_t)gp * SN); const f32x4* ti = (const f32x4*)((const float*)(F.ws + WS_TAB + TB_BI) + (size_t)gp * SN);
#pragma unroll
      for (int q4 = 0; q4 < 4; ++q4) { const f32x4 a = tb[q4], c = ti[q4]; br[4 * q4] = a[0]; br[4 * q4 + 1] = a[1]; br[4 * q4 + 2] = a[2]; br[4 * q4 + 3] = a[3]; bi[4 * q4] = c[0]; bi[4 * q4 + 1] = c[1]; bi[4 * q4 + 2] = c[2]; bi[4 * q4 + 3] = c[3]; } }
#pragma unroll
    for (int n = 0; n < SN; ++n) { crv[n] = args.in[16][(g * SN + n) * SP + p]; civ[n] = args.in[17][(g * SN + n) * SP + p]; }
    const float ar = ((const float*)(F.ws + WS_TAB + TB_AR))[gp], ai = ((const float*)(F.ws + WS_TAB + TB_AI))[gp];
    const float dnv = args.in[18][g * SN + (p & 15)];
    for (int bb = b0; bb < MS; bb += 4 * bstep) {
        if (bb != b0) {
#pragma unroll
            for (int k = 0; k < 4; ++k) { const int b = bb + k * bstep;
                if (b < MS) { uq[k] = PSl[(size_t)b * INC]; xq[k] = args.in[3][(size_t)(b * SG + g) * SP + p]; yq[k] = args.in[4][(size_t)(b * SG + g) * SP + p]; } }
        }
#pragma unroll
        for (int k = 0; k < 4; ++k) { const int b = bb + k * bstep;
            if (b < MS) {
                float un = uq[k]; un += __shfl_xor(un, 16); un += __shfl_xor(un, 32);
                const float x0r = xq[k], x0i = yq[k];
                float bur = 0.f, bui = 0.f;
#pragma unroll
                for (int n = 0; n < SN; ++n) { const float u = __builtin_bit_cast(float, __builtin_amdgcn_readlane(__builtin_bit_cast(int, un), n)); bur += br[n] * u; bui += bi[n] * u; }
                const float xr = ar * x0r - ai * x0i + bur, xi = ar * x0i + ai * x0r + bui;
                float yv = 0.f;
#pragma unroll
                for (int n = 0; n < SN; ++n) { const float sm = wave_sum(crv[n] * xr - civ[n] * xi); if ((p & 15) == n) yv = sm; }
                F.out[O_RES + (size_t)(b * SG + g) * SP + p] = xr; F.out[O_IMS + (size_t)(b * SG + g) * SP + p] = xi;
                if (p < 16) { const float y = yv + dnv * un; Y[(size_t)(MP + b) * SW + g * SN + p] = (bf16)f2bf(gelu_tanh(y)); }
            }
        }
    }
}
constexpr int S5_XLOC = 0, S5_XIN = 8192, S5_XIM = 32768;
__device__ __forceinline__ void s5_unit(Frame& F, const Args& args, int b, int g) {
    LAS unsigned char* lds = F.lds;
    const bf16* UBg = (const bf16*)(F.ws + WS_UB) + (size_t)g * MPAD * 16; bf16* Y = (bf16*)(F.ws + WS_Y);
    const float* tar = (const float*)(F.ws + WS_TAB + TB_AR); const float* tai = (const float*)(F.ws + WS_TAB + TB_AI);
    const float* tbr = (const float*)(F.ws + WS_TAB + TB_BR); const float* tbi = (const float*)(F.ws + WS_TAB + TB_BI);
    const int w = F.wave, lane = launder(F.lane), c = lane & 31, h = lane >> 5;
    const size_t rb = (size_t)b * SEQ;
    bf16x8 bfr[4];
#pragma unroll
    for (int f = 0; f < 4; ++f) { const float* src = ((f >> 1) ? tbi : tbr) + (size_t)(g * SP + c + 32 * (f & 1)) * SN + 8 * h;
        const f32x4 v0 = *(const f32x4*)src, v1 = *(const f32x4*)(src + 4);
        v4u t; t.x = cvtpk(v0[0], v0[1]); t.y = cvtpk(v0[2], v0[3]); t.z = cvtpk(v1[0], v1[1]); t.w = cvtpk(v1[2], v1[3]); bfr[f] = __builtin_bit_cast(bf16x8, t); }
    float ar[2], ai[2];
#pragma unroll
    for (int ps = 0; ps < 2; ++ps) { ar[ps] = tar[g * SP + c + 32 * ps]; ai[ps] = tai[g * SP + c + 32 * ps]; }
    const int rho = lane & 31, hr = (rho >> 2) & 1, ir = (rho & 3) + 4 * (rho >> 3);
    const bf16* arow = UBg + (rb + 128 * (size_t)(2 * w + hr) + ir) * 16 + 8 * h;
    f32x16 zero16;
#pragma unroll
    for (int i = 0; i < 16; ++i) zero16[i] = 0.f;
    float xr[2] = {0.f, 0.f}, xi[2] = {0.f, 0.f};
    bf16x8 afr[8];
#pragma unroll
    for (int blk = 0; blk < 8; ++blk) afr[blk] = *(const bf16x8*)(arow + (size_t)blk * 256);
#pragma unroll
    for (int blk = 0; blk < 8; ++blk) {
        const bf16x8 A = afr[blk];
        f32x16 bu[4];
#pragma unroll
        for (int f = 0; f < 4; ++f) bu[f] = MFMA32(A, bfr[f], zero16);
#pragma unroll
        for (int i = 0; i < 16; ++i)
#pragma unroll
            for (int ps = 0; ps < 2; ++ps) { const float nr = fmaf(ar[ps], xr[ps], fmaf(-ai[ps], xi[ps], bu[ps][i])), ni = fmaf(ar[ps], xi[ps], fmaf(ai[ps], xr[ps], bu[2 + ps][i])); xr[ps] = nr; xi[ps] = ni; }
    }
    LAS f32x2v* xloc = (LAS f32x2v*)(lds + S5_XLOC); LAS f32x2v* xin = (LAS f32x2v*)(lds + S5_XIN);
#pragma unroll
    for (int ps = 0; ps < 2; ++ps) xloc[(2 * w + h) * 64 + c + 32 * ps] = (f32x2v){xr[ps], xi[ps]};
    LDS_WAIT(); __syncthreads();
    if (w == 0) {
        float a_r = tar[g * SP + lane], a_i = tai[g * SP + lane];
#pragma unroll
        for (int k = 0; k < 7; ++k) { const float nr = a_r * a_r - a_i * a_i, ni = 2.0f * a_r * a_i; a_r = nr; a_i = ni; }
        float sr = 0.f, si = 0.f;
        for (int sgm = 0; sgm < 16; ++sgm) { xin[sgm * 64 + lane] = (f32x2v){sr, si}; const f32x2v l = xloc[sgm * 64 + lane];
            const float nr = a_r * sr - a_i * si + l.x, ni = a_r * si + a_i * sr + l.y; sr = nr; si = ni; }
        F.out[O_REP + (size_t)(b * SG + g) * SP + lane] = sr; F.out[O_IMP + (size_t)(b * SG + g) * SP + lane] = si;
    }
    LDS_WAIT(); __syncthreads();
#pragma unroll
    for (int ps = 0; ps < 2; ++ps) { const f32x2v v = xin[(2 * w + h) * 64 + c + 32 * ps]; xr[ps] = v.x; xi[ps] = v.y; }
    bf16x8 cfr[4];
    { const int n = lane & 15, kq = lane >> 4;
#pragma unroll
      for (int ks = 0; ks < 4; ++ks) { const float* src = ((ks >> 1) ? args.in[17] : args.in[16]) + (size_t)(g * SN + n) * SP + 32 * (ks & 1) + 8 * kq; const float sgn = (ks >> 1) ? -1.0f : 1.0f;
          const f32x4 v0 = *(const f32x4*)src * sgn, v1 = *(const f32x4*)(src + 4) * sgn;
          v4u t; t.x = cvtpk(v0[0], v0[1]); t.y = cvtpk(v0[2], v0[3]); t.z = cvtpk(v1[0], v1[1]); t.w = cvtpk(v1[2], v1[3]); cfr[ks] = __builtin_bit_cast(bf16x8, t); } }
    const int tq = lane & 15, nq = lane >> 4;
    const f32x4 dn = *(const f32x4*)(args.in[18] + g * SN + 4 * nq);
    LAS unsigned char* xim = lds + S5_XIM + w * 8192;
    v2u uvs[8][2];
#pragma unroll
    for (int blk = 0; blk < 8; ++blk)
#pragma unroll
        for (int sq = 0; sq < 2; ++sq) uvs[blk][sq] = *(const v2u*)(UBg + (rb + 128 * (size_t)(2 * w + sq) + 16 * blk + tq) * 16 + 4 * nq);
#pragma unroll
    for (int blk = 0; blk < 8; ++blk) {
        const bf16x8 A = afr[blk];
        f32x16 bu[4];
#pragma unroll
        for (int f = 0; f < 4; ++f) bu[f] = MFMA32(A, bfr[f], zero16);
#pragma unroll
        for (int i = 0; i < 16; ++i)
#pragma unroll
            for (int ps = 0; ps < 2; ++ps) { const float nr = fmaf(ar[ps], xr[ps], fmaf(-ai[ps], xi[ps], bu[ps][i])), ni = fmaf(ar[ps], xi[ps], fmaf(ai[ps], xr[ps], bu[2 + ps][i])); xr[ps] = nr; xi[ps] = ni; bu[ps][i] = nr; bu[2 + ps][i] = ni; }
#pragma unroll
        for (int f = 0; f < 4; ++f) { LAS unsigned char* dst = xim + h * 4096 + ((f >> 1) * 64 + (f & 1) * 32 + c) * 32;
            *(LAS bf16x8*)dst = pack8(bu[f], 0); *(LAS bf16x8*)(dst + 16) = pack8(bu[f], 1); }
        LDS_WAIT(); asm volatile("" ::: "memory");
#pragma unroll
        for (int sq = 0; sq < 2; ++sq) {
            f32x4 yT = (f32x4){0.f, 0.f, 0.f, 0.f};
#pragma unroll
            for (int ks = 0; ks < 4; ++ks) {
                LAS unsigned char* base = xim + sq * 4096 + (32 * ks + 8 * nq + (tq >> 2)) * 32 + 8 * (tq & 3);
                const bf16x8 B = cat8(lds_tr(base), lds_tr(base + 4 * 32));
                yT = MFMA16(cfr[ks], B, yT);
            }
            const size_t row = rb + 128 * (size_t)(2 * w + sq) + 16 * blk + tq;
            const v2u uv = uvs[blk][sq];
            const float y0 = gelu_tanh(yT[0] + dn[0] * bf_lo(uv.x)), y1 = gelu_tanh(yT[1] + dn[1] * bf_hi(uv.x)), y2 = gelu_tanh(yT[2] + dn[2] * bf_lo(uv.y)), y3 = gelu_tanh(yT[3] + dn[3] * bf_hi(uv.y));
            v2u wv; wv.x = cvtpk(y0, y1); wv.y = cvtpk(y2, y3); *(v2u*)(Y + row * SW + g * SN + 4 * nq) = wv;
        }
        LDS_WAIT(); asm volatile("" ::: "memory");
    }
    __syncthreads();
}
__device__ __forceinline__ void p2_phase(Frame& F, const Args& args, int mask) {
    if (mask & 1) for (int pu = F.vcu; pu < 256; pu += F.G) { const int bh = pu >> 3, jj = pu & 7; for (int k2 = 0; k2 < 2; ++k2) ret_unit(F, bh >> 3, bh & 7, k2 ? 15 - jj : jj, k2 != 0, k2 ? -1 : 15 - jj); }
    if (mask & 2) for (int u5 = F.vcu; u5 < NBATCH * SG; u5 += F.G) s5_unit(F, args, u5 >> 6, u5 & 63);
    (void)0;
    const float* PSr = (const float*)(F.ws + WS_PS);
    const int it0 = F.vcu * NTHR + F.tid, its = F.G * NTHR;
    f32x4 xs[2][4];
    if (mask & 8) {
#pragma unroll
      for (int k = 0; k < 2; ++k) { const int it = it0 + k * its;
        if (it < MS * (5120 / 4)) { const float* p = PSr + (size_t)(it / 1280) * INC + 5120 + 4 * (it % 1280);
#pragma unroll
          for (int sl = 0; sl < 4; ++sl) xs[k][sl] = *(const f32x4*)(p + (size_t)sl * PS_SLAB); } }
    }
    const int gw = F.vcu * NWAVES + F.wave, NGW = F.G * NWAVES;
    if (mask & 8) { if (NGW % SG == 0) s5_sample_wave(F, args, gw % SG, gw / SG, NGW / SG); else for (int v = gw; v < MS * SG; v += NGW) s5_sample_wave(F, args, v % SG, v / SG, MS); }
    if (mask & 8) {
      for (int it = it0, k = 0; it < MS * (5120 / 4); it += its, ++k) { const int b = it / 1280, n = 5120 + 4 * (it % 1280);
        f32x4 x;
        if (k == 0) x = (xs[0][0] + xs[0][1]) + (xs[0][2] + xs[0][3]);
        else if (k == 1) x = (xs[1][0] + xs[1][1]) + (xs[1][2] + xs[1][3]);
        else { const float* p = PSr + (size_t)b * INC + n; x = (*(const f32x4*)p + *(const f32x4*)(p + PS_SLAB)) + (*(const f32x4*)(p + 2 * PS_SLAB) + *(const f32x4*)(p + 3 * PS_SLAB)); }
        f32x4 o; for (int e = 0; e < 4; ++e) { const float sg = sigmoidf_(x[e]); o[e] = n < 6144 ? x[e] * sg : sg; }
        bf16* dst = n < 6144 ? (bf16*)(F.ws + WS_ZB) + (size_t)(MP + b) * SW + (n - 5120) : (n < 8192 ? (bf16*)(F.ws + WS_GAS) + (size_t)b * DM + (n - 6144) : (bf16*)(F.ws + WS_GBS) + (size_t)b * DM + (n - 8192));
        *(v2u*)dst = pk4(o); } }
}

template <int NT>
__device__ __forceinline__ void sk_acc(f32x4 (&acc)[NT], const bf16* X, const bf16* Wt, int K, int n0, int wave, int lane) {
    const int kq = lane >> 4;
    const bf16* xp = X + (size_t)(16 * wave + (lane & 15)) * K + 8 * kq;
    const bf16* wp = Wt + (size_t)(n0 + (lane & 15)) * K + 8 * kq;
#pragma unroll
    for (int nt = 0; nt < NT; ++nt) acc[nt] = (f32x4){0.f, 0.f, 0.f, 0.f};
#pragma unroll 8
    for (int ks = 0; ks < K / 32; ++ks) {
        const bf16x8 a = *(const bf16x8*)(xp + 32 * ks);
#pragma unroll
        for (int nt = 0; nt < NT; ++nt) { const bf16x8 bw = *(const bf16x8*)(wp + (size_t)nt * 16 * K + 32 * ks); acc[nt] = MFMA16(bw, a, acc[nt]); }
    }
}
__device__ __forceinline__ f32x4 ld4bf(const bf16* p) { const v2u w = *(const v2u*)p; return (f32x4){bf_lo(w.x), bf_hi(w.x), bf_lo(w.y), bf_hi(w.y)}; }
__device__ __forceinline__ void p3_sample_ret(Frame& F, const Args& args, int idx, int nidle, int v0, int v1) {
    f32x4 Scur[8], Snxt[8]; float pc[2], pn[2];
    const float* PS = (const float*)(F.ws + WS_PS);
    int v = v0 + idx;
    if (v < v1) ret_sample_load(Scur, pc, args.in[2] + (size_t)v * DK * DK, PS, v, F.tid);
    for (; v < v1; v += nidle) {
        const bool hasn = v + nidle < v1;
        if (hasn) ret_sample_load(Snxt, pn, args.in[2] + (size_t)(v + nidle) * DK * DK, PS, v + nidle, F.tid);
        ret_sample_unit(F, v / NH, v % NH, Scur, pc, F.out + O_RS + (size_t)v * DK * DK);
        if (hasn) { pc[0] = pn[0]; pc[1] = pn[1];
#pragma unroll
            for (int i = 0; i < 8; ++i) Scur[i] = Snxt[i]; }
    }
}
__device__ __forceinline__ void sk_p3(Frame& F, const Args& args, int idx, int nidle);
template <int KS4>
__device__ __forceinline__ void skw_acc(f32x4 (&acc)[4], const bf16* X, const bf16* Wt, int K, int k0, int n0, int lane) {
    const int kq = lane >> 4;
    const bf16* xp = X + (size_t)(lane & 15) * K + k0 + 8 * kq;
    const bf16* wp = Wt + (size_t)(n0 + (lane & 15)) * K + k0 + 8 * kq;
    bf16x8 af[KS4][4], wf[KS4];
#pragma unroll
    for (int ks = 0; ks < KS4; ++ks) { wf[ks] = *(const bf16x8*)(wp + 32 * ks);
#pragma unroll
        for (int mt = 0; mt < 4; ++mt) af[ks][mt] = *(const bf16x8*)(xp + (size_t)mt * 16 * K + 32 * ks); }
#pragma unroll
    for (int ks = 0; ks < KS4; ++ks)
#pragma unroll
        for (int mt = 0; mt < 4; ++mt) acc[mt] = MFMA16(wf[ks], af[ks][mt], acc[mt]);
}
__device__ __forceinline__ f32x4 skw_reduce(Frame& F, const f32x4 (&acc)[4], int lane) {
    LAS f32x4* red = (LAS f32x4*)F.lds;
#pragma unroll
    for (int mt = 0; mt < 4; ++mt) red[(F.wave * 64 + 16 * mt + (lane & 15)) * 4 + (lane >> 4)] = acc[mt];
    LDS_WAIT(); __syncthreads();
    f32x4 sum = (f32x4){0.f, 0.f, 0.f, 0.f};
    if (F.tid < 256) {
#pragma unroll
        for (int wv = 0; wv < 8; ++wv) sum += red[wv * 256 + F.tid]; }
    LDS_WAIT(); __syncthreads();
    return sum;
}
constexpr int SKL_OFF = 32768, SKL_WAVE = 16 * (512 + 16);
template <int KW>
__device__ __forceinline__ void skl_acc(f32x4 (&acc)[4], const bf16* X, const bf16* Wt, int ld, int k0, int n0, LAS unsigned char* wl, int lane) {
    constexpr int RB = 2 * KW, LPR = RB / 16, RPI = 64 / LPR, NI = 16 / RPI, KS = KW / 32, PB = RB + 16;
    const int lr = lane / LPR, lc = lane % LPR, m15 = lane & 15, kq = lane >> 4;
    const bf16* wsrc = Wt + (size_t)(n0 + lr) * ld + k0 + 8 * lc;
    const bf16* xsrc = X + (size_t)lr * ld + k0 + 8 * lc;
    LAS unsigned char* wdst = wl + lr * PB + 16 * lc;
    LAS unsigned char* frd = wl + m15 * PB + 16 * kq;
    v4u wv[NI], xv[NI];
#pragma unroll
    for (int i = 0; i < NI; ++i) wv[i] = *(const v4u*)(wsrc + (size_t)i * RPI * ld);
#pragma unroll
    for (int i = 0; i < NI; ++i) xv[i] = *(const v4u*)(xsrc + (size_t)i * RPI * ld);
#pragma unroll
    for (int i = 0; i < NI; ++i) *(LAS v4u*)(wdst + i * RPI * PB) = wv[i];
    LDS_WAIT(); asm volatile("" ::: "memory");
    bf16x8 wf[KS];
#pragma unroll
    for (int ks = 0; ks < KS; ++ks) wf[ks] = *(const LAS bf16x8*)(frd + 64 * ks);
    LDS_WAIT(); asm volatile("" ::: "memory");
#pragma unroll
    for (int mt = 0; mt < 4; ++mt) {
#pragma unroll
        for (int i = 0; i < NI; ++i) *(LAS v4u*)(wdst + i * RPI * PB) = xv[i];
        if (mt < 3) {
#pragma unroll
            for (int i = 0; i < NI; ++i) xv[i] = *(const v4u*)(xsrc + (size_t)((mt + 1) * 16 + i * RPI) * ld); }
        LDS_WAIT(); asm volatile("" ::: "memory");
        bf16x8 xf[KS];
#pragma unroll
        for (int ks = 0; ks < KS; ++ks) xf[ks] = *(const LAS bf16x8*)(frd + 64 * ks);
        LDS_WAIT(); asm volatile("" ::: "memory");
#pragma unroll
        for (int ks = 0; ks < KS; ++ks) acc[mt] = MFMA16(wf[ks], xf[ks], acc[mt]);
    }
}
__device__ __forceinline__ void sk_p3(Frame& F, const Args& args, int idx, int nidle) {
    for (int task = idx; task < 2 * (SW / 16); task += nidle) {
        const int ct = task >> 1, r0 = 64 * (task & 1);
        const int lane = launder(F.lane) & 63; f32x4 acc[4];
#pragma unroll
        for (int mt = 0; mt < 4; ++mt) acc[mt] = (f32x4){0.f, 0.f, 0.f, 0.f};
        skl_acc<128>(acc, (const bf16*)(F.ws + WS_Y) + (size_t)(MP + r0) * SW, (const bf16*)(F.ws + WS_WGLU), SW, 128 * F.wave, 16 * ct, F.lds + SKL_OFF + F.wave * SKL_WAVE, lane);
        const f32x4 gsum = skw_reduce(F, acc, lane);
        const int tid = launder(F.tid) & 511;
        if (tid < 256) { const int m = r0 + (tid >> 2), n = 16 * ct + 4 * (tid & 3); const size_t off = (size_t)(MP + m) * SW + n;
            const f32x4 gg = gsum + *(const f32x4*)(args.in[20] + n), yv = ld4bf((const bf16*)(F.ws + WS_Y) + off), zv = ld4bf((const bf16*)(F.ws + WS_ZB) + off);
            f32x4 o; for (int e = 0; e < 4; ++e) o[e] = yv[e] * sigmoidf_(gg[e]) * zv[e];
            *(v2u*)((bf16*)(F.ws + WS_AAB) + (size_t)(MP + m) * (2 * SW) + SW + n) = pk4(o); }
    }
}
__device__ __forceinline__ void sk_p4(Frame& F) {
    for (int task = F.vcu; task < 2 * (DM / 16); task += F.G) {
        const int ct = task >> 1, r0 = 64 * (task & 1);
        const int lane = launder(F.lane) & 63; f32x4 acc[4];
        const bf16* X = (const bf16*)(F.ws + WS_AAB) + (size_t)(MP + r0) * 2 * RW;
#pragma unroll
        for (int mt = 0; mt < 4; ++mt) acc[mt] = (f32x4){0.f, 0.f, 0.f, 0.f};
        skl_acc<128>(acc, X, (const bf16*)(F.ws + WS_WPA), 2 * RW, 128 * F.wave, 16 * ct, F.lds + SKL_OFF + F.wave * SKL_WAVE, lane);
        const f32x4 ya = skw_reduce(F, acc, lane);
#pragma unroll
        for (int mt = 0; mt < 4; ++mt) acc[mt] = (f32x4){0.f, 0.f, 0.f, 0.f};
        skl_acc<128>(acc, X, (const bf16*)(F.ws + WS_WPA), 2 * RW, RW + 128 * F.wave, 16 * ct, F.lds + SKL_OFF + F.wave * SKL_WAVE, lane);
        const f32x4 yb = skw_reduce(F, acc, lane);
        const int tid = launder(F.tid) & 511;
        if (tid < 256) { const size_t goff = (size_t)(r0 + (tid >> 2)) * DM + 16 * ct + 4 * (tid & 3), off = goff + (size_t)MP * DM;
            const f32x4 o = ld4bf((const bf16*)(F.ws + WS_GAS) + goff) * ya + ld4bf((const bf16*)(F.ws + WS_GBS) + goff) * yb;
            *(v2u*)((bf16*)(F.ws + WS_MRG) + off) = pk4(o); }
    }
}
__device__ __forceinline__ void sk_p5(Frame& F) {
    for (int task = F.vcu; task < 2 * (DM / 16); task += F.G) {
        const int ct = task >> 1, r0 = 64 * (task & 1);
        const int lane = launder(F.lane) & 63; f32x4 acc[4];
        const bf16* X = (const bf16*)(F.ws + WS_MRG) + (size_t)(MP + r0) * DM;
#pragma unroll
        for (int mt = 0; mt < 4; ++mt) acc[mt] = (f32x4){0.f, 0.f, 0.f, 0.f};
        skl_acc<256>(acc, X, (const bf16*)(F.ws + WS_WOUT), DM, 256 * F.wave, 16 * ct, F.lds + SKL_OFF + F.wave * SKL_WAVE, lane);
        const f32x4 o = skw_reduce(F, acc, lane);
        const int tid = launder(F.tid) & 511;
        if (tid < 256) *(v2u*)((bf16*)(F.ws + WS_OUT) + (size_t)(MP + r0 + (tid >> 2)) * DM + 16 * ct + 4 * (tid & 3)) = pk4(o);
    }
}

__device__ __forceinline__ void p6_load(v2u (&ov)[8], f32x4 (&xv)[8], const bf16* OUT, const Args& args, int m, int lane) {
    const float* xrow = m < MP ? args.in[0] + (size_t)m * DM : args.in[1] + (size_t)(m - MP) * DM;
    const GAS v2u* orow = (const GAS v2u*)(OUT + (size_t)m * DM) + lane; const GAS f32x4* xr = (const GAS f32x4*)xrow + lane;
#pragma unroll
    for (int j = 0; j < 8; ++j) { ov[j] = orow[64 * j]; xv[j] = __builtin_nontemporal_load(xr + 64 * j); }
}
__device__ __forceinline__ void p6_final(Frame& F, const Args& args) {
    const bf16* OUT = (const bf16*)(F.ws + WS_OUT);
    const int gw = F.vcu * NWAVES + F.wave, NGW = F.G * NWAVES;
    f32x4 gq[8];
    { const GAS f32x4* gr = (const GAS f32x4*)args.in[10] + F.lane;
#pragma unroll
      for (int j = 0; j < 8; ++j) gq[j] = gr[64 * j]; }
    v2u oa[8], ob[8]; f32x4 xa[8], xb[8];
    int m = gw;
    if (m < MV) p6_load(oa, xa, OUT, args, m, F.lane);
    for (; m < MV; m += NGW) {
        const bool hasn = m + NGW < MV;
        if (hasn) p6_load(ob, xb, OUT, args, m + NGW, F.lane);
        float* yrow = m < MP ? F.out + O_YP + (size_t)m * DM : F.out + O_YS + (size_t)(m - MP) * DM;
        f32x4 v[8]; float s = 0.f;
#pragma unroll
        for (int j = 0; j < 8; ++j) { v[j] = (f32x4){bf_lo(oa[j].x), bf_hi(oa[j].x), bf_lo(oa[j].y), bf_hi(oa[j].y)}; s += (v[j].x * v[j].x + v[j].y * v[j].y) + (v[j].z * v[j].z + v[j].w * v[j].w); }
        const float rstd = 1.0f / sqrtf(wave_sum(s) * (1.f / DM) + EPSF);
        GAS f32x4* yo = (GAS f32x4*)yrow + F.lane;
#pragma unroll
        for (int j = 0; j < 8; ++j) __builtin_nontemporal_store(xa[j] + v[j] * rstd * gq[j], yo + 64 * j);
        if (hasn) {
#pragma unroll
            for (int j = 0; j < 8; ++j) { oa[j] = ob[j]; xa[j] = xb[j]; } }
    }
}

__global__ void __launch_bounds__(NTHR, 2) fwd_kernel(Args args) {
    extern __shared__ __attribute__((aligned(16))) unsigned char lds[];
    Frame F;
    F.lds = (LAS unsigned char*)lds;
    F.MISC = (volatile LAS unsigned*)(F.lds + MISC_OFF);
    F.tid = threadIdx.x; F.lane = F.tid & 63; F.wave = __builtin_amdgcn_readfirstlane(F.tid >> 6);
    F.G = gridDim.x; { const int bx = blockIdx.x; F.vcu = (F.G % 8 == 0) ? (bx % 8) * (F.G / 8) + bx / 8 : bx; }
    F.out = args.out; F.ws = args.ws;
    for (int u = F.tid; u < (LDS_BYTES - LDSCTL_OFF) / 4; u += NTHR) ((LAS unsigned*)(F.lds + LDSCTL_OFF))[u] = 0u;
    __syncthreads();
    unsigned* ctl = (unsigned*)(args.ws + WS_CTL);
    XcdBarrier bar; bar.bar = ctl + CW_BAR + args.li * XCD_BAR_WORDS; bar.x = 0; bar.st = nullptr;
    const int lo = args.ph_lo, hi = args.ph_hi;
    if (hi - lo > 1) bar = xcd_barrier_post(ctl + CW_BAR + args.li * XCD_BAR_WORDS, F.MISC + 8);
#define IN(k) (lo <= (k) && (k) < hi)
#define BOTH(k) (IN(k) && IN((k) + 1))
#define GRID_BAR() xcd_barrier(bar)

    if (IN(0)) for (int rep = 0; rep < (REP_PHASE == 0 ? 2 : 1); ++rep) { p0_prologue(F, args); if (BOTH(0)) GRID_BAR(); }

    if (IN(1)) for (int rep = 0; rep < (REP_PHASE == 1 ? 2 : 1); ++rep) {
        pg8::Gemm g{(const bf16*)(F.ws + WS_H), (const bf16*)(F.ws + WS_WIN), nullptr, nullptr, DM};
        pg8::ProjOrder S; S.init(MP, INC, F.G, (int)blockIdx.x);
        EpiProj E{(bf16*)(F.ws + WS_Q), (bf16*)(F.ws + WS_K), (bf16*)(F.ws + WS_V), (bf16*)(F.ws + WS_ZA), (bf16*)(F.ws + WS_UB), (bf16*)(F.ws + WS_ZB), (bf16*)(F.ws + WS_GA), (bf16*)(F.ws + WS_GB),
                  (const float*)(F.ws + WS_TAB + TB_COS), (const float*)(F.ws + WS_TAB + TB_SIN), (float*)(F.ws + WS_PS)};
        { const int nun = MP / 256 * (INC / 256) + 4 * (INC / 256), rem = nun % F.G;
          if (rem == 0) p1_convert_rest(F, args, (int)blockIdx.x, F.G); else if ((int)blockIdx.x >= rem) p1_convert_rest(F, args, (int)blockIdx.x - rem, F.G - rem);
          __syncthreads(); }
        pg8::gemm_phase<EpiProj, pg8::ProjOrder, true, true>(F.lds, g, S, E);
        if (BOTH(1)) GRID_BAR();
    }

    if (IN(2)) for (int rep = 0; rep < (REP_PHASE == 2 ? 2 : 1); ++rep) { p2_phase(F, args, args.pad ? args.pad : 15); if (BOTH(2)) GRID_BAR(); }

    if (IN(3)) for (int rep = 0; rep < (REP_PHASE == 3 ? 2 : 1); ++rep) {
        pg8::Gemm g{(const bf16*)(F.ws + WS_Y), (const bf16*)(F.ws + WS_WGLU), nullptr, nullptr, SW};
        pg8::StaticOrder S; S.init(MP, SW, F.G, (int)blockIdx.x);
        EpiGlu E{(const bf16*)(F.ws + WS_Y), (const bf16*)(F.ws + WS_ZB), (bf16*)(F.ws + WS_AAB), args.in[20]};
        pg8::gemm_phase<EpiGlu, pg8::StaticOrder, true, true>(F.lds, g, S, E);
        if (F.G > 128) { if ((int)blockIdx.x >= 128) sk_p3(F, args, (int)blockIdx.x - 128, F.G - 128); } else sk_p3(F, args, (int)blockIdx.x, F.G);
        if (F.G == 256) { if ((int)blockIdx.x >= 128) p3_sample_ret(F, args, (int)blockIdx.x - 128, 128, 0, 768); else p3_sample_ret(F, args, (int)blockIdx.x, 128, 768, MS * NH); }
        else if (F.G > 128) { if ((int)blockIdx.x >= 128) p3_sample_ret(F, args, (int)blockIdx.x - 128, F.G - 128, 0, MS * NH); } else p3_sample_ret(F, args, (int)blockIdx.x, F.G, 0, MS * NH);
        if (BOTH(3)) GRID_BAR();
    }

    if (IN(4)) for (int rep = 0; rep < (REP_PHASE == 4 ? 2 : 1); ++rep) {
        pg8::Gemm g{(const bf16*)(F.ws + WS_AAB), (const bf16*)(F.ws + WS_WPA), nullptr, nullptr, 2 * RW};
        pg8::StaticOrder S; S.init(MP, DM, F.G, (int)blockIdx.x);
        EpiMerge E{(const unsigned char*)(F.ws + WS_G8A), (const unsigned char*)(F.ws + WS_G8B), (bf16*)(F.ws + WS_MRG)};
        sk_p4(F);
        pg8::gemm_phase<EpiMerge, pg8::StaticOrder, true, true>(F.lds, g, S, E);
        if (BOTH(4)) GRID_BAR();
    }

    const bool fuse5 = false;
    if (IN(5)) for (int rep = 0; rep < (REP_PHASE == 5 ? 2 : 1); ++rep) {
        pg8::Gemm g{(const bf16*)(F.ws + WS_MRG), (const bf16*)(F.ws + WS_WOUT), nullptr, nullptr, DM};
        pg8::StaticOrder S; S.init(MP, DM, F.G, (int)blockIdx.x);
        {
            EpiOutBf16 E{(bf16*)(F.ws + WS_OUT), DM};
            pg8::gemm_phase<EpiOutBf16, pg8::StaticOrder, true, true>(F.lds, g, S, E);
            sk_p5(F);
            if (BOTH(5)) GRID_BAR();
        }
    }

    if (IN(6) && !fuse5) for (int rep = 0; rep < (REP_PHASE == 6 ? 2 : 1); ++rep) { p6_final(F, args); if (REP_PHASE == 6 && rep == 0) GRID_BAR(); }
#undef IN
#undef BOTH
#undef GRID_BAR
}

extern "C" void kernel_launch(void* const* d_in, const int* in_sizes, int n_in, void* d_out, int out_size, void* d_ws, size_t ws_size, hipStream_t stream) {
    static int grid = 0;
    if (grid == 0) {
        if (n_in != 21 || out_size != (int)O_END || ws_size < WS_END2) { fprintf(stderr, "kernel_launch: unexpected shapes: n_in %d out %d ws %zu\n", n_in, out_size, ws_size); grid = -1; return; }
        int dev = 0, cus = 0, per_cu = 0;
        if (hipGetDevice(&dev) != hipSuccess || hipDeviceGetAttribute(&cus, hipDeviceAttributeMultiprocessorCount, dev) != hipSuccess) { grid = -1; return; }
        if (hipFuncSetAttribute((const void*)fwd_kernel, hipFuncAttributeMaxDynamicSharedMemorySize, LDS_BYTES) != hipSuccess) { fprintf(stderr, "kernel_launch: hipFuncSetAttribute failed\n"); grid = -1; return; }
        if (hipOccupancyMaxActiveBlocksPerMultiprocessor(&per_cu, (const void*)fwd_kernel, NTHR, LDS_BYTES) != hipSuccess || per_cu < 1) { fprintf(stderr, "kernel_launch: occupancy query says %d\n", per_cu); (void)hipGetLastError(); grid = -1; return; }
        grid = cus;
    }
    if (grid < 0) return;
    (void)hipMemsetAsync((char*)d_ws + WS_CTL, 0, CTL_ZERO_BYTES, stream);
    Args a{};
    for (int i = 0; i < 21; ++i) a.in[i] = (const float*)d_in[i];
    a.out = (float*)d_out; a.ws = (unsigned char*)d_ws;
#if MK_N_LAUNCHES == 1
    a.ph_lo = 0; a.ph_hi = N_PHASES; a.li = 0;
    hipLaunchKernelGGL(fwd_kernel, dim3(grid), dim3(NTHR), LDS_BYTES, stream, a);
#else
    { const int seq[] = {PROBE_SEQ};
      for (unsigned q = 0; q < sizeof(seq) / sizeof(seq[0]); ++q) { a.ph_lo = seq[q] & 15; a.ph_hi = (seq[q] & 15) + 1; a.li = 0; a.pad = seq[q] >> 4; hipLaunchKernelGGL(fwd_kernel, dim3(grid), dim3(NTHR), LDS_BYTES, stream, a); } }
#endif
}
```

Baseline: 631.5 us.

## Retune persistent megakernel phases: tile order, layouts, barrier, retention chunking, GLU epilogue

```diff
diff --git a/kernel.hip b/kernel.hip
--- a/kernel.hip
+++ b/kernel.hip
@@ -40,18 +40,23 @@
     }
     __host__ __device__ int kofs(const Unit&, int) const { return 0; }
     __host__ __device__ int ktiles(const Unit&, int K) const { return K / BK; }
+    __host__ __device__ bool half_m(const Unit&) const { return false; }
 };
 struct ProjOrder {
     StaticOrder so; int G, c;
     __host__ __device__ void init(int M, int N, int G_, int c_) { so.init(M, N, G_, c_); G = G_; c = c_; }
     __host__ __device__ bool next(int i, Unit& u) const {
         const long L = (long)i * G + c;
-        if (L < so.nwg) return so.next(i, u);
+        if (L < so.nwg) {
+            if (!so.next(i, u)) return false;
+            if (so.nN == 40) u.pn = (int)((0x5948237160ull >> (4 * (u.pn >> 2))) & 15ull) * 4 + (u.pn & 3);
+            return true; }
         const int si = (int)(L - so.nwg); if (si >= 4 * so.nN) return false;
         u.pm = so.nM; u.pn = si % so.nN; u.z = 1 + si / so.nN; return true;
     }
     __host__ __device__ int kofs(const Unit& u, int) const { return u.z ? (u.z - 1) * 512 : 0; }
     __host__ __device__ int ktiles(const Unit& u, int K) const { return u.z ? 512 / BK : K / BK; }
+    __host__ __device__ bool half_m(const Unit& u) const { return u.z != 0; }
 };
 struct PairOrder {
     int nM, nN, ntile, G, c;
@@ -62,6 +67,7 @@
     }
     __host__ __device__ int kofs(const Unit&, int) const { return 0; }
     __host__ __device__ int ktiles(const Unit&, int K) const { return K / BK; }
+    __host__ __device__ bool half_m(const Unit&) const { return false; }
 };
 
 __device__ __forceinline__ unsigned cvt_pk_bf16(float lo, float hi) { unsigned r; asm volatile("v_cvt_pk_bf16_f32 %0, %1, %2" : "=v"(r) : "v"(lo), "v"(hi)); return r; }
@@ -110,7 +116,7 @@
     bf16x8 At[4][2], B0[2][2], B1[2][2];
     const char* cA = PG8_PA(cur); const char* cB = PG8_PB(cur);
     if constexpr (SP2) {
-        PG8_STAGE(PG8_SB(0, 0), cB, voffB); PG8_STAGE(PG8_SB(0, 1), cB + hstep, voffB); PG8_STAGE(PG8_SA(0, 0), cA, voffA); PG8_STAGE(PG8_SA(0, 1), cA + hstep, voffA);
+        PG8_STAGE(PG8_SB(0, 0), cB, voffB); PG8_STAGE(PG8_SB(0, 1), cB + hstep, voffB); PG8_STAGE(PG8_SA(0, 0), cA, voffA); PG8_STAGE(PG8_SA(0, 1), cA + (S.half_m(cur) ? 0 : hstep), voffA);
         if (wr == 1) PG8_BAR;
         PG8_WAIT_V(2); PG8_BAR;
         PG8_STAGE(PG8_SB(1, 0), cB + kstep, voffB); PG8_STAGE(PG8_SA(1, 0), cA + kstep, voffA); PG8_STAGE(PG8_SB(1, 1), cB + hstep + kstep, voffB);
@@ -126,6 +132,7 @@
         const bool has_next = S.next(ui + 1, nxt);
         const char* nA = has_next ? PG8_PA(nxt) : cA; const char* nB = has_next ? PG8_PB(nxt) : cB;
         const int nt = S.ktiles(cur, K);
+        const size_t hsA = S.half_m(cur) ? 0 : hstep, hsN = has_next ? (S.half_m(nxt) ? 0 : hstep) : hsA;
         for (int t = 0; t < nt; t += 2) {
             if constexpr (Epi::MIDHOOK) { if (t == nt / 2) E.mid(acc, cur, wr, wc, fr, fq); }
             const bool last = (t == nt - 2);
@@ -133,11 +140,11 @@
             const char* a2 = last ? nA : cA + (size_t)(t + 2) * kstep; const char* b2 = last ? nB : cB + (size_t)(t + 2) * kstep;
             const char* a3 = a2 + kstep; const char* b3 = b2 + kstep;
             if constexpr (SP2) {
-            PG8_LDB(B0, 0, 0); PG8_LDB(B1, 0, 1); PG8_SCHED; PG8_LDA(At, 0, 0); PG8_STAGE(PG8_SA(1, 1), a1 + hstep, voffA);
+            PG8_LDB(B0, 0, 0); PG8_LDB(B1, 0, 1); PG8_SCHED; PG8_LDA(At, 0, 0); PG8_STAGE(PG8_SA(1, 1), a1 + hsA, voffA);
             PG8_WAIT_V(8); PG8_WAIT_L(0); PG8_BAR; PG8_MMA(0, 0, At, B0); PG8_MMA(0, 1, At, B1); PG8_BAR; PG8_SCHED;
             PG8_LDA(At, 0, 1); PG8_STAGE(PG8_SB(0, 0), b2, voffB); PG8_STAGE(PG8_SB(0, 1), b2 + hstep, voffB); PG8_STAGE(PG8_SA(0, 0), a2, voffA);
             PG8_WAIT_V(8); PG8_WAIT_L(0); PG8_BAR; PG8_MMA(1, 0, At, B0); PG8_MMA(1, 1, At, B1); PG8_BAR; PG8_SCHED;
-            PG8_LDB(B0, 1, 0); PG8_LDB(B1, 1, 1); PG8_SCHED; PG8_LDA(At, 1, 0); PG8_STAGE(PG8_SA(0, 1), a2 + hstep, voffA);
+            PG8_LDB(B0, 1, 0); PG8_LDB(B1, 1, 1); PG8_SCHED; PG8_LDA(At, 1, 0); PG8_STAGE(PG8_SA(0, 1), a2 + (last ? hsN : hsA), voffA);
             PG8_WAIT_V(8); PG8_WAIT_L(0); PG8_BAR; PG8_MMA(0, 0, At, B0); PG8_MMA(0, 1, At, B1); PG8_BAR; PG8_SCHED;
             PG8_LDA(At, 1, 1); PG8_STAGE(PG8_SB(1, 0), b3, voffB); PG8_STAGE(PG8_SB(1, 1), b3 + hstep, voffB); PG8_STAGE(PG8_SA(1, 0), a3, voffA);
             PG8_WAIT_V(8); PG8_WAIT_L(0); PG8_BAR; PG8_MMA(1, 0, At, B0); PG8_MMA(1, 1, At, B1); PG8_BAR; PG8_SCHED;
@@ -161,7 +168,7 @@
             }
         }
         if constexpr (ALIGN_EPI) { if (wr == 0) PG8_BAR; }
-        if constexpr (!Epi::AFTER_DRAIN) E(acc, cur, wr, wc, fr, fq);
+        if constexpr (!Epi::AFTER_DRAIN) E(acc, cur, wr, wc, fr, fq); else { if (has_next) E(acc, cur, wr, wc, fr, fq); }
         if (!has_next) break;
 #pragma unroll
         for (int a = 0; a < 2; ++a)
@@ -305,10 +312,9 @@
             if (og + 1u == (tg + 1u) * nx) xb_add(&bar[XB_TOPGEN], 1u);
             else XB_SPIN(xb_ld(&bar[XB_TOPGEN]) == tg, bar);
             __builtin_amdgcn_fence(__ATOMIC_ACQUIRE, "agent");
-            xb_add(&bar[XB_XGEN(b.x)], 1u);
             asm volatile("s_waitcnt vmcnt(0)" ::: "memory");
         } else {
-            XB_SPIN(xb_ld(&bar[XB_XGEN(b.x)]) == gen, bar);
+            XB_SPIN(xb_ld(&bar[XB_TOPGEN]) == gen, bar);
             __builtin_amdgcn_fence(__ATOMIC_ACQUIRE, "agent");
             asm volatile("s_waitcnt vmcnt(0)" ::: "memory");
         }
@@ -335,10 +341,8 @@
     return __builtin_bit_cast(float, __builtin_amdgcn_readlane(__builtin_bit_cast(int, v), 63));
 }
 __device__ __forceinline__ float gelu_tanh(float x) {
-    const float u = 0.7978845608028654f * (x + 0.044715f * x * x * x);
-    const float e = __expf(2.0f * u);
-    const float th = 1.0f - 2.0f * __builtin_amdgcn_rcpf(e + 1.0f);
-    return 0.5f * x * (1.0f + th);
+    const float t = x * fmaf(x * x, -0.10294324f, -2.3022082f);
+    return x * __builtin_amdgcn_rcpf(1.0f + __builtin_amdgcn_exp2f(t));
 }
 __device__ __forceinline__ float sigmoidf_(float x) { return __builtin_amdgcn_rcpf(1.0f + __expf(-x)); }
 
@@ -402,22 +406,26 @@
 #pragma unroll
               for (int i = 0; i < 32; ++i) wa[i] = wb[i]; }
       } }
-    for (int it = gw; it < I_GLU; it += NGW) p0_transpose_item<false>(args.in[19], SW, SW, WgluT, scr, it, F.lane);
+    for (int it = (NGW % 4 == 0) ? ((gw & 3) == 1 ? gw >> 2 : I_GLU) : gw; it < I_GLU; it += (NGW % 4 == 0) ? NGW / 4 : NGW) p0_transpose_item<false>(args.in[19], SW, SW, WgluT, scr, it, F.lane);
     bf16* H = (bf16*)(F.ws + WS_H);
     { f32x4 ra[8], rb[8]; int m = gw;
 #define XROW(mm) ((mm) < MP ? args.in[0] + (size_t)(mm) * DM : args.in[1] + (size_t)((mm) - MP) * DM)
-      if (m < MV) rms_row_load(ra, XROW(m), F.lane);
-      for (; m < MV; m += NGW) {
-          const bool hasn = m + NGW < MV;
-          if (hasn) rms_row_load(rb, XROW(m + NGW), F.lane);
+      const bool spread = (NGW == 2048) && (MP % NGW == 0), extra = spread && (gw % 16 == 0);
+      int mnext = extra ? gw : gw + NGW; const int mend = spread ? MP : MV;
+      if (extra) m = MP + gw / 16;
+      if (m < MV) {
+        rms_row_load(ra, XROW(m), F.lane);
+        for (;; m = mnext, mnext += NGW) {
+          const bool hasn = mnext < mend;
+          if (hasn) rms_row_load(rb, XROW(mnext), F.lane);
           rms_row_finish(ra, args.in[5], H + (size_t)m * DM, F.lane);
-          if (hasn) {
-#pragma unroll
-              for (int j = 0; j < 8; ++j) ra[j] = rb[j]; }
-      }
+          if (!hasn) break;
+#pragma unroll
+          for (int j = 0; j < 8; ++j) ra[j] = rb[j];
+        } }
 #undef XROW
     }
-    for (int m = MV + gw; m < MPAD; m += NGW) { GAS unsigned long long* o8 = (GAS unsigned long long*)(H + (size_t)m * DM) + F.lane;
+    for (int m = (NGW % 16 == 0) ? ((gw & 15) == 8 ? MV + (gw >> 4) : MPAD) : MV + gw; m < MPAD; m += (NGW % 16 == 0) ? NGW / 16 : NGW) { GAS unsigned long long* o8 = (GAS unsigned long long*)(H + (size_t)m * DM) + F.lane;
 #pragma unroll
         for (int j = 0; j < 8; ++j) o8[64 * j] = 0ull; }
     const int gt = F.vcu * NTHR + F.tid, NGT = F.G * NTHR;
@@ -427,7 +435,8 @@
         const double inv = exp((double)d * (-9.210340371976184 / 64.0)), ang = pos * inv;
         const double red = ang - 6.283185307179586476925 * rint(ang * 0.15915494309189533577);
         float sn, cs; sincosf((float)red, &sn, &cs);
-        tcos[i] = cs; tsin[i] = sn;
+        const int ti = ((d >> 2) * 2049 + pi) * 4 + (d & 3);
+        tcos[ti] = cs; tsin[ti] = sn;
     }
     float* tar = (float*)(F.ws + WS_TAB + TB_AR); float* tai = (float*)(F.ws + WS_TAB + TB_AI);
     float* tbr = (float*)(F.ws + WS_TAB + TB_BR); float* tbi = (float*)(F.ws + WS_TAB + TB_BI);
@@ -483,7 +492,7 @@
             for (int ai = 0; ai < 2; ++ai)
 #pragma unroll
                 for (int m = 0; m < 4; ++m) { const int row = row0 + ai * 128 + m * 16; const int pi = row < MP ? (row & (SEQ - 1)) : 2048;
-                    csq[ai][m] = *(const f32x4*)(tcos + pi * 64 + d0); snq[ai][m] = *(const f32x4*)(tsin + pi * 64 + d0); }
+                    csq[ai][m] = *(const f32x4*)(tcos + ((d0 >> 2) * 2049 + pi) * 4); snq[ai][m] = *(const f32x4*)(tsin + ((d0 >> 2) * 2049 + pi) * 4); }
 #pragma unroll
             for (int ai = 0; ai < 2; ++ai)
 #pragma unroll
@@ -535,12 +544,14 @@
                         if (seg == 4) {
                             const int col = col0 + bj * 128, g = col >> 4, half = (col >> 3) & 1;
                             *(v4u*)(base + ((size_t)g * MPAD + (row0 + ai * 128 + m * 16)) * 16 + 8 * half) = w;
+                        } else if (seg == 5) {
+                            *(v4u*)((unsigned char*)base + (size_t)(u.pm * 4 + (u.pn - 20)) * 131072 + (size_t)((ai * 4 + m) * 2 + bj) * 8192 + (size_t)(((wr * 4 + wc) * 64) + fq * 16 + fr) * 16) = w;
                         } else *(v4u*)(rowp + bj * 128) = w; } }
         }
     }
 };
 struct EpiGlu {
-    static constexpr bool MIDHOOK = false, AFTER_DRAIN = false, PERM = true;
+    static constexpr bool MIDHOOK = false, AFTER_DRAIN = true, PERM = true;
     const bf16* Y; const bf16* ZB; bf16* AB; const float* bias;
     __device__ __forceinline__ void operator()(const f32x4 (&acc)[2][2][4][2], const Unit& u, int wr, int wc, int fr, int fq) const {
         const int row0 = u.pm * 256 + wr * 64 + fr, col0 = u.pn * 256 + wc * 32 + 8 * fq;
@@ -553,7 +564,8 @@
 #pragma unroll
             for (int m = 0; m < 4; ++m)
 #pragma unroll
-                for (int bj = 0; bj < 2; ++bj) { const size_t off = (size_t)(row0 + ai * 128 + m * 16) * SW + col0 + bj * 128; yq[m][bj] = *(const v4u*)(Y + off); zq[m][bj] = *(const v4u*)(ZB + off); }
+                for (int bj = 0; bj < 2; ++bj) { const size_t off = (size_t)(row0 + ai * 128 + m * 16) * SW + col0 + bj * 128; yq[m][bj] = *(const v4u*)(Y + off);
+                    zq[m][bj] = *(const v4u*)((const unsigned char*)ZB + (size_t)(u.pm * 4 + u.pn) * 131072 + (size_t)((ai * 4 + m) * 2 + bj) * 8192 + (size_t)(((wr * 4 + wc) * 64) + fq * 16 + fr) * 16); }
 #pragma unroll
             for (int m = 0; m < 4; ++m)
 #pragma unroll
@@ -568,6 +580,42 @@
                     v4u w; w.x = cvt_pk_bf16(o[0], o[1]); w.y = cvt_pk_bf16(o[2], o[3]); w.z = cvt_pk_bf16(o[4], o[5]); w.w = cvt_pk_bf16(o[6], o[7]);
                     *(v4u*)(AB + (size_t)(row0 + ai * 128 + m * 16) * (2 * SW) + SW + col0 + bj * 128) = w; }
         }
+    }
+    __device__ __forceinline__ void fused(const f32x4 (&acc)[2][2][4][2], const Unit& u, int wr, int wc, int fr, int fq, PG8_LAS unsigned char* lds, int wid, int lane) const {
+        asm volatile("" : "+v"(fr), "+v"(fq), "+v"(lane));
+        { const bf16* ybase = Y + (size_t)(u.pm * 256) * SW + u.pn * 256;
+#pragma unroll
+          for (int i = 0; i < 16; ++i) { const int q = wid * 16 + i, R = 2 * q + (lane >> 5), p = lane & 31;
+              __builtin_amdgcn_global_load_lds((const unsigned*)(ybase + (size_t)R * SW + 8 * (p ^ (R & 15))), (PG8_LAS unsigned*)(lds + 1024 * q), 16, 0, 0); } }
+        const int row0 = u.pm * 256 + wr * 64 + fr, col0 = u.pn * 256 + wc * 32 + 8 * fq;
+        f32x4 bq[2][2];
+#pragma unroll
+        for (int bj = 0; bj < 2; ++bj) { bq[bj][0] = *(const f32x4*)(bias + col0 + bj * 128); bq[bj][1] = *(const f32x4*)(bias + col0 + bj * 128 + 4); }
+        v4u zq[2][4][2];
+        { const unsigned char* zt = (const unsigned char*)ZB + (size_t)(u.pm * 4 + u.pn) * 131072 + (size_t)(((wr * 4 + wc) * 64) + fq * 16 + fr) * 16;
+#pragma unroll
+          for (int ai = 0; ai < 2; ++ai)
+#pragma unroll
+            for (int m = 0; m < 4; ++m)
+#pragma unroll
+                for (int bj = 0; bj < 2; ++bj) zq[ai][m][bj] = *(const v4u*)(zt + (size_t)((ai * 4 + m) * 2 + bj) * 8192); }
+        asm volatile("s_waitcnt vmcnt(0)" ::: "memory"); __syncthreads();
+#pragma unroll
+        for (int ai = 0; ai < 2; ++ai)
+#pragma unroll
+            for (int m = 0; m < 4; ++m)
+#pragma unroll
+                for (int bj = 0; bj < 2; ++bj) { const int R = wr * 64 + ai * 128 + m * 16 + fr, c = wc * 4 + bj * 16 + fq;
+                    const v4u yv = *(const PG8_LAS v4u*)(lds + 512 * R + 16 * (c ^ (R & 15))), zv = zq[ai][m][bj];
+                    const f32x4 g0 = acc[ai][bj][m][0] + bq[bj][0], g1 = acc[ai][bj][m][1] + bq[bj][1];
+                    float o[8];
+                    o[0] = bf_lo(yv.x) * sigmoidf_(g0[0]) * bf_lo(zv.x); o[1] = bf_hi(yv.x) * sigmoidf_(g0[1]) * bf_hi(zv.x);
+                    o[2] = bf_lo(yv.y) * sigmoidf_(g0[2]) * bf_lo(zv.y); o[3] = bf_hi(yv.y) * sigmoidf_(g0[3]) * bf_hi(zv.y);
+                    o[4] = bf_lo(yv.z) * sigmoidf_(g1[0]) * bf_lo(zv.z); o[5] = bf_hi(yv.z) * sigmoidf_(g1[1]) * bf_hi(zv.z);
+                    o[6] = bf_lo(yv.w) * sigmoidf_(g1[2]) * bf_lo(zv.w); o[7] = bf_hi(yv.w) * sigmoidf_(g1[3]) * bf_hi(zv.w);
+                    v4u w; w.x = cvt_pk_bf16(o[0], o[1]); w.y = cvt_pk_bf16(o[2], o[3]); w.z = cvt_pk_bf16(o[4], o[5]); w.w = cvt_pk_bf16(o[6], o[7]);
+                    *(v4u*)(AB + (size_t)(row0 + ai * 128 + m * 16) * (2 * SW) + SW + col0 + bj * 128) = w; }
+        asm volatile("s_waitcnt lgkmcnt(0)" ::: "memory"); __syncthreads();
     }
 };
 struct EpiMerge {
@@ -683,40 +731,58 @@
             accS[e2] = MFMA32(A, B, accS[e2]); }
     }
 }
-__device__ __forceinline__ void ret_unit(Frame& F, int b, int hd, int j, bool primed, int nj) {
+__device__ __forceinline__ void ret_prime(LAS unsigned char* lds, const bf16* Qg, const bf16* ZAg, const bf16* KSg, const bf16* Vg, size_t tokb, int j, size_t toks, int hcol, int wave, int lane) {
+    ret_stage(lds + 2 * 32768, Qg, Qg + 64 * (size_t)RW, tokb + 128 * (size_t)j, hcol, wave, lane);
+    ret_stage(lds + 3 * 32768, ZAg, ZAg + 64 * (size_t)RW, tokb + 128 * (size_t)j, hcol, wave, lane);
+    ret_stage(lds, KSg, Vg, toks, hcol, wave, lane);
+    ret_stage(lds + 32768, KSg, Vg, toks + 64, hcol, wave, lane);
+}
+__device__ __forceinline__ void ret_prime3(LAS unsigned char* lds, const bf16* Qg, const bf16* ZAg, const bf16* KSg, const bf16* Vg, size_t tokb, int j, size_t toks, int hcol, int wave, int lane) {
+    ret_stage(lds + 2 * 32768, Qg, Qg + 64 * (size_t)RW, tokb + 128 * (size_t)j, hcol, wave, lane);
+    ret_stage(lds + 3 * 32768, ZAg, ZAg + 64 * (size_t)RW, tokb + 128 * (size_t)j, hcol, wave, lane);
+    ret_stage(lds, KSg, Vg, toks, hcol, wave, lane);
+}
+__device__ __forceinline__ void ret_unit(Frame& F, int b, int hd, int j, bool primed, int nj, int n0, int nn0, bool fold, f32x16 (&accS)[2]) {
     LAS unsigned char* lds = F.lds;
     const bf16* Qg = (const bf16*)(F.ws + WS_Q); const bf16* KSg = (const bf16*)(F.ws + WS_K); const bf16* Vg = (const bf16*)(F.ws + WS_V);
     const int w = F.wave; int lane = launder(F.lane); int h = lane >> 5, r = lane & 31;
     const int hi2 = w >> 1, eh = w & 1;
     const float lg2 = log2f(1.0f - exp2f(-5.0f - (float)hd)), g128 = exp2f(128.0f * lg2);
     const size_t tokb = (size_t)b * SEQ; const int hcol = hd * DK;
-    f32x16 accS[2], accO[2];
-#pragma unroll
-    for (int i = 0; i < 16; ++i) { accS[0][i] = 0.f; accS[1][i] = 0.f; accO[0][i] = 0.f; accO[1][i] = 0.f; }
+    f32x16 accO[2];
+    const size_t toks = tokb + 64 * (size_t)n0;
+#pragma unroll
+    for (int i = 0; i < 16; ++i) { accO[0][i] = 0.f; accO[1][i] = 0.f; }
+    if (n0 == 0) {
+#pragma unroll
+        for (int i = 0; i < 16; ++i) { accS[0][i] = 0.f; accS[1][i] = 0.f; } }
     bf16x8 qf[8]; v2u zq[2][4];
-    { const bf16* qrow = Qg + (tokb + 128 * (size_t)j + 32 * hi2 + r) * RW + hcol + 4 * h;
-#pragma unroll
-      for (int ks = 0; ks < 8; ++ks) { const v2u lo = *(const v2u*)(qrow + 16 * ks), hi = *(const v2u*)(qrow + 16 * ks + 8); v4u t; t.x = lo.x; t.y = lo.y; t.z = hi.x; t.w = hi.y; qf[ks] = __builtin_bit_cast(bf16x8, t); }
-      const bf16* zrow = (const bf16*)(F.ws + WS_ZA) + (tokb + 128 * (size_t)j + 32 * hi2 + r) * RW + hcol + 4 * h;
+    unsigned ba[2], bb[2][2];
+#pragma unroll
+    for (int t = 0; t < 2; ++t) { ba[t] = tr_base<false>(lane, hi2, t); bb[0][t] = tr_base<false>(lane, 2 * eh, t); bb[1][t] = tr_base<false>(lane, 2 * eh + 1, t); }
+    const int nprev = 2 * j - n0, NS = nprev + 2;
+#define RT_SLOT(n) (lds + (((n) & 3) << 15))
+    if (!primed) ret_prime(lds, Qg, (const bf16*)(F.ws + WS_ZA), KSg, Vg, tokb, j, toks, hcol, w, lane);
+    asm volatile("s_waitcnt vmcnt(8)" ::: "memory");
+    __builtin_amdgcn_s_barrier(); asm volatile("" ::: "memory");
+    { const unsigned sw = swz16((unsigned)r), rx = 32u * (sw >> 1), c0 = 16u * (sw & 1), c1 = 16u * ((sw & 1) ^ 1);
+      LAS unsigned char* qrow = lds + 2 * 32768 + 256u * (32 * hi2 + r) + 8u * h;
+#pragma unroll
+      for (int ks = 0; ks < 8; ++ks) { const unsigned ax = (32u * ks) ^ rx; const v2u lo = *(const LAS v2u*)(qrow + ax + c0), hi = *(const LAS v2u*)(qrow + ax + c1);
+          v4u t; t.x = lo.x; t.y = lo.y; t.z = hi.x; t.w = hi.y; qf[ks] = __builtin_bit_cast(bf16x8, t); }
+      LAS unsigned char* zrow = lds + 3 * 32768 + 256u * (32 * hi2 + r) + 8u * h;
 #pragma unroll
       for (int e2 = 0; e2 < 2; ++e2)
 #pragma unroll
-        for (int g4 = 0; g4 < 4; ++g4) zq[e2][g4] = *(const v2u*)(zrow + 32 * (2 * eh + e2) + 8 * g4); }
-    unsigned ba[2], bb[2][2];
-#pragma unroll
-    for (int t = 0; t < 2; ++t) { ba[t] = tr_base<false>(lane, hi2, t); bb[0][t] = tr_base<false>(lane, 2 * eh, t); bb[1][t] = tr_base<false>(lane, 2 * eh + 1, t); }
-    const int nprev = 2 * j, NS = nprev + 2;
-#define RT_SLOT(n) (lds + (((n) & 3) << 15))
-    if (!primed) {
-        ret_stage(RT_SLOT(0), KSg, Vg, tokb, hcol, w, lane);
-        ret_stage(RT_SLOT(1), KSg, Vg, tokb + 64, hcol, w, lane);
-        if (NS > 2) ret_stage(RT_SLOT(2), KSg, Vg, tokb + 128, hcol, w, lane);
-    }
+        for (int g4 = 0; g4 < 4; ++g4) zq[e2][g4] = *(const LAS v2u*)(zrow + 16u * ((unsigned)(4 * (2 * eh + e2) + g4) ^ sw)); }
+    LDS_WAIT();
+    __builtin_amdgcn_s_barrier(); asm volatile("" ::: "memory");
+    if (NS > 2) ret_stage(RT_SLOT(2), KSg, Vg, toks + 128, hcol, w, lane);
     if (NS > 2) asm volatile("s_waitcnt vmcnt(8)" ::: "memory"); else asm volatile("s_waitcnt vmcnt(0)" ::: "memory");
     __builtin_amdgcn_s_barrier(); asm volatile("" ::: "memory");
     for (int n = 0; n < nprev; ++n) {
         const bool more = n + 3 < NS;
-        if (more) ret_stage(RT_SLOT(n + 3), KSg, Vg, tokb + 64 * (size_t)(n + 3), hcol, w, lane);
+        if (more) ret_stage(RT_SLOT(n + 3), KSg, Vg, toks + 64 * (size_t)(n + 3), hcol, w, lane);
         ret_state_update(accS, RT_SLOT(n), ba, bb);
         if (n & 1) { accS[0] = accS[0] * g128; accS[1] = accS[1] * g128; }
         if (more) asm volatile("s_waitcnt vmcnt(8) lgkmcnt(0)" ::: "memory"); else asm volatile("s_waitcnt vmcnt(0) lgkmcnt(0)" ::: "memory");
@@ -778,8 +844,9 @@
                         const bf16x8 A = *(const LAS bf16x8*)(sx + ((dt * 4 + 2 * eh + e2) * 2 + s) * 1024 + lane * 16);
                         accO[e2] = MFMA32(A, qf[2 * dt + s], accO[e2]); }
         }
-        if (j == 15) ret_state_update(accS, buf, ba, bb);
-    }
+        if (j == 15 || fold) ret_state_update(accS, buf, ba, bb);
+    }
+    if (fold) { accS[0] = accS[0] * g128; accS[1] = accS[1] * g128; }
 #undef RT_SLOT
     if (j == 15) {
         float* So = F.out + O_RP + (size_t)(b * NH + hd) * DK * DK;
@@ -791,9 +858,7 @@
     lane = launder(F.lane); h = lane >> 5; r = lane & 31;
     if (nj >= 0) {
         __syncthreads();
-        ret_stage(lds, KSg, Vg, tokb, hcol, w, lane);
-        ret_stage(lds + 32768, KSg, Vg, tokb + 64, hcol, w, lane);
-        if (2 * nj + 2 > 2) ret_stage(lds + 65536, KSg, Vg, tokb + 128, hcol, w, lane);
+        ret_prime3(lds, Qg, (const bf16*)(F.ws + WS_ZA), KSg, Vg, tokb, nj, tokb + 64 * (size_t)nn0, hcol, w, lane);
     }
     bf16* AA = (bf16*)(F.ws + WS_AAB);
     const float sc = exp2f((float)(32 * tt + r + 1) * lg2);
@@ -806,18 +871,27 @@
     LAS f32x2v* stat = (LAS f32x2v*)(lds + RT_STAT);
     if (h == 0) stat[(32 * tt + r) * 2 + eh] = (f32x2v){s1, s2};
     LDS_WAIT(); __syncthreads();
+    LAS unsigned char* oimg = lds + 32768;
     { const f32x2v a = stat[(32 * tt + r) * 2], c = stat[(32 * tt + r) * 2 + 1];
       const float mean = (a.x + c.x) * (1.0f / 128.0f), var = fmaxf((a.y + c.y) * (1.0f / 128.0f) - mean * mean, 0.f), rstd = 1.0f / sqrtf(var + EPSF);
-      const size_t ro = (tokb + 128 * (size_t)j + 32 * tt + r) * (2 * RW) + hcol;
+      const unsigned sw = swz16((unsigned)r);
+      LAS unsigned char* orow = oimg + 256u * (32 * tt + r) + 8u * h;
 #pragma unroll
       for (int e2 = 0; e2 < 2; ++e2)
 #pragma unroll
-        for (int g4 = 0; g4 < 4; ++g4) { const int e0 = 32 * (2 * eh + e2) + 8 * g4 + 4 * h;
+        for (int g4 = 0; g4 < 4; ++g4) {
             const v2u zv = zq[e2][g4];
             const float o0 = (accO[e2][4 * g4] - mean) * rstd * bf_lo(zv.x), o1 = (accO[e2][4 * g4 + 1] - mean) * rstd * bf_hi(zv.x);
             const float o2 = (accO[e2][4 * g4 + 2] - mean) * rstd * bf_lo(zv.y), o3 = (accO[e2][4 * g4 + 3] - mean) * rstd * bf_hi(zv.y);
-            v2u wv; wv.x = cvtpk(o0, o1); wv.y = cvtpk(o2, o3); *(v2u*)(AA + ro + e0) = wv; } }
-    __syncthreads();
+            v2u wv; wv.x = cvtpk(o0, o1); wv.y = cvtpk(o2, o3); *(LAS v2u*)(orow + 16u * ((unsigned)(4 * (2 * eh + e2) + g4) ^ sw)) = wv; } }
+    LDS_WAIT(); __syncthreads();
+    { const int tid = launder(F.tid) & 511;
+#pragma unroll
+      for (int i = 0; i < 4; ++i) { const unsigned idx = (unsigned)tid + 512u * i, row = idx >> 4, c = idx & 15u;
+          const v4u v = *(const LAS v4u*)(oimg + 256u * row + 16u * (c ^ swz16(row)));
+          *(v4u*)(AA + (tokb + 128 * (size_t)j + row) * (2 * RW) + hcol + 8 * c) = v; } }
+    LDS_WAIT(); __syncthreads();
+    if (nj >= 0) ret_stage(lds + 32768, KSg, Vg, tokb + 64 * (size_t)nn0 + 64, hcol, w, launder(F.lane));
 }
 __device__ __forceinline__ float ps_sum(const float* PS, int b, int n) {
     const float* p = PS + (size_t)b * INC + n; return (p[0] + p[PS_SLAB]) + (p[2 * PS_SLAB] + p[3 * PS_SLAB]);
@@ -838,7 +912,8 @@
     { const int d = tid & 127, part = tid >> 7;
       if (part < 2) { const int dl = d & 63;
           const float x1 = px[0], x2 = px[1];
-          const float cs = ((const float*)(F.ws + WS_TAB + TB_COS))[2048 * 64 + dl], sn = ((const float*)(F.ws + WS_TAB + TB_SIN))[2048 * 64 + dl];
+          const int ti = ((dl >> 2) * 2049 + 2048) * 4 + (dl & 3);
+          const float cs = ((const float*)(F.ws + WS_TAB + TB_COS))[ti], sn = ((const float*)(F.ws + WS_TAB + TB_SIN))[ti];
           const float o = d < 64 ? x1 * cs - x2 * sn : x1 * sn + x2 * cs;
           if (part == 0) sq[d] = o; else sk[d] = o * (0.08838834764831845f / gam);
       } else { const float x = px[0]; if (part == 2) sv[d] = x; else sz[d] = x * sigmoidf_(x); } }
@@ -863,14 +938,14 @@
         AA[ro + tid] = (bf16)f2bf(on * sz[tid]); }
     __syncthreads();
 }
-__device__ __forceinline__ void s5_sample_wave(Frame& F, const Args& args, int g, int b0, int bstep) {
+__device__ __forceinline__ void s5_sample_wave(Frame& F, const Args& args, int g, int b0, int bstep, int bend) {
     bf16* Y = (bf16*)(F.ws + WS_Y);
     const int p = launder(F.lane) & 63, gp = g * SP + p;
     const float* PSl = (const float*)(F.ws + WS_PS) + (size_t)(p >> 4) * PS_SLAB + 4096 + g * SN + (p & 15);
     float uq[4], xq[4], yq[4];
 #pragma unroll
     for (int k = 0; k < 4; ++k) { const int b = b0 + k * bstep; uq[k] = 0.f; xq[k] = 0.f; yq[k] = 0.f;
-        if (b < MS) { uq[k] = PSl[(size_t)b * INC]; xq[k] = args.in[3][(size_t)(b * SG + g) * SP + p]; yq[k] = args.in[4][(size_t)(b * SG + g) * SP + p]; } }
+        if (b < bend) { uq[k] = PSl[(size_t)b * INC]; xq[k] = args.in[3][(size_t)(b * SG + g) * SP + p]; yq[k] = args.in[4][(size_t)(b * SG + g) * SP + p]; } }
     float br[SN], bi[SN], crv[SN], civ[SN];
     { const f32x4* tb = (const f32x4*)((const float*)(F.ws + WS_TAB + TB_BR) + (size_t)gp * SN); const f32x4* ti = (const f32x4*)((const float*)(F.ws + WS_TAB + TB_BI) + (size_t)gp * SN);
 #pragma unroll
@@ -879,24 +954,32 @@
     for (int n = 0; n < SN; ++n) { crv[n] = args.in[16][(g * SN + n) * SP + p]; civ[n] = args.in[17][(g * SN + n) * SP + p]; }
     const float ar = ((const float*)(F.ws + WS_TAB + TB_AR))[gp], ai = ((const float*)(F.ws + WS_TAB + TB_AI))[gp];
     const float dnv = args.in[18][g * SN + (p & 15)];
-    for (int bb = b0; bb < MS; bb += 4 * bstep) {
+    for (int bb = b0; bb < bend; bb += 4 * bstep) {
         if (bb != b0) {
 #pragma unroll
             for (int k = 0; k < 4; ++k) { const int b = bb + k * bstep;
-                if (b < MS) { uq[k] = PSl[(size_t)b * INC]; xq[k] = args.in[3][(size_t)(b * SG + g) * SP + p]; yq[k] = args.in[4][(size_t)(b * SG + g) * SP + p]; } }
+                if (b < bend) { uq[k] = PSl[(size_t)b * INC]; xq[k] = args.in[3][(size_t)(b * SG + g) * SP + p]; yq[k] = args.in[4][(size_t)(b * SG + g) * SP + p]; } }
         }
 #pragma unroll
         for (int k = 0; k < 4; ++k) { const int b = bb + k * bstep;
-            if (b < MS) {
+            if (b < bend) {
                 float un = uq[k]; un += __shfl_xor(un, 16); un += __shfl_xor(un, 32);
                 const float x0r = xq[k], x0i = yq[k];
                 float bur = 0.f, bui = 0.f;
 #pragma unroll
                 for (int n = 0; n < SN; ++n) { const float u = __builtin_bit_cast(float, __builtin_amdgcn_readlane(__builtin_bit_cast(int, un), n)); bur += br[n] * u; bui += bi[n] * u; }
                 const float xr = ar * x0r - ai * x0i + bur, xi = ar * x0i + ai * x0r + bui;
-                float yv = 0.f;
-#pragma unroll
-                for (int n = 0; n < SN; ++n) { const float sm = wave_sum(crv[n] * xr - civ[n] * xi); if ((p & 15) == n) yv = sm; }
+                float v8[8], v4[4], v2[2], yv;
+                { const bool b3 = (p & 8) != 0, b2 = (p & 4) != 0, b1 = (p & 2) != 0, b0 = (p & 1) != 0;
+#pragma unroll
+                  for (int n = 0; n < 8; ++n) { const float lo = crv[n] * xr - civ[n] * xi, hi = crv[n + 8] * xr - civ[n + 8] * xi;
+                      v8[n] = (b3 ? hi : lo) + dpp_f<0x128, 0xF>(b3 ? lo : hi); }
+#pragma unroll
+                  for (int n = 0; n < 4; ++n) v4[n] = (b2 ? v8[n + 4] : v8[n]) + dpp_f<0x141, 0xF>(b2 ? v8[n] : v8[n + 4]);
+#pragma unroll
+                  for (int n = 0; n < 2; ++n) v2[n] = (b1 ? v4[n + 2] : v4[n]) + dpp_f<0x4E, 0xF>(b1 ? v4[n] : v4[n + 2]);
+                  yv = (b0 ? v2[1] : v2[0]) + dpp_f<0xB1, 0xF>(b0 ? v2[0] : v2[1]);
+                  yv += __shfl_xor(yv, 16); yv += __shfl_xor(yv, 32); }
                 F.out[O_RES + (size_t)(b * SG + g) * SP + p] = xr; F.out[O_IMS + (size_t)(b * SG + g) * SP + p] = xi;
                 if (p < 16) { const float y = yv + dnv * un; Y[(size_t)(MP + b) * SW + g * SN + p] = (bf16)f2bf(gelu_tanh(y)); }
             }
@@ -1002,11 +1085,14 @@
     __syncthreads();
 }
 __device__ __forceinline__ void p2_phase(Frame& F, const Args& args, int mask) {
-    if (mask & 1) for (int pu = F.vcu; pu < 256; pu += F.G) { const int bh = pu >> 3, jj = pu & 7; for (int k2 = 0; k2 < 2; ++k2) ret_unit(F, bh >> 3, bh & 7, k2 ? 15 - jj : jj, k2 != 0, k2 ? -1 : 15 - jj); }
+    if (mask & 1) for (int pu = F.vcu; pu < 256; pu += F.G) { const int bh = pu >> 3, jj = pu & 7; f32x16 accS[2];
+        ret_unit(F, bh >> 3, bh & 7, jj, false, 15 - jj, 0, 2 * jj + 2, true, accS);
+        ret_unit(F, bh >> 3, bh & 7, 15 - jj, true, -1, 2 * jj + 2, 0, false, accS); }
     if (mask & 2) for (int u5 = F.vcu; u5 < NBATCH * SG; u5 += F.G) s5_unit(F, args, u5 >> 6, u5 & 63);
     (void)0;
     const float* PSr = (const float*)(F.ws + WS_PS);
-    const int it0 = F.vcu * NTHR + F.tid, its = F.G * NTHR;
+    const bool wsplit = F.G == 256; const int jjs = F.vcu & 7;
+    const int it0 = wsplit ? (jjs >= 2 ? ((F.vcu >> 3) * 6 + jjs - 2) * NTHR + F.tid : MS * (5120 / 4)) : F.vcu * NTHR + F.tid, its = wsplit ? 192 * NTHR : F.G * NTHR;
     f32x4 xs[2][4];
     if (mask & 8) {
 #pragma unroll
@@ -1016,7 +1102,12 @@
           for (int sl = 0; sl < 4; ++sl) xs[k][sl] = *(const f32x4*)(p + (size_t)sl * PS_SLAB); } }
     }
     const int gw = F.vcu * NWAVES + F.wave, NGW = F.G * NWAVES;
-    if (mask & 8) { if (NGW % SG == 0) s5_sample_wave(F, args, gw % SG, gw / SG, NGW / SG); else for (int v = gw; v < MS * SG; v += NGW) s5_sample_wave(F, args, v % SG, v / SG, MS); }
+    if (mask & 8) {
+      if (F.G == 256) {
+          const int bh = F.vcu >> 3, jj = F.vcu & 7;
+          const int m = 2 * (int)((0x44322100u >> (4 * jj)) & 15u), o = 8 * (int)((0xC8531000u >> (4 * jj)) & 15u) + (F.wave >> 1) * m;
+          if (m) s5_sample_wave(F, args, 2 * bh + (F.wave & 1), o, 1, o + m);
+      } else if (NGW % SG == 0) s5_sample_wave(F, args, gw % SG, gw / SG, NGW / SG, MS); else for (int v = gw; v < MS * SG; v += NGW) s5_sample_wave(F, args, v % SG, v / SG, MS, MS); }
     if (mask & 8) {
       for (int it = it0, k = 0; it < MS * (5120 / 4); it += its, ++k) { const int b = it / 1280, n = 5120 + 4 * (it % 1280);
         f32x4 x;
@@ -1184,11 +1275,15 @@
 #pragma unroll
       for (int j = 0; j < 8; ++j) gq[j] = gr[64 * j]; }
     v2u oa[8], ob[8]; f32x4 xa[8], xb[8];
-    int m = gw;
-    if (m < MV) p6_load(oa, xa, OUT, args, m, F.lane);
-    for (; m < MV; m += NGW) {
-        const bool hasn = m + NGW < MV;
-        if (hasn) p6_load(ob, xb, OUT, args, m + NGW, F.lane);
+    const bool spread = (NGW == 2048) && (MP % NGW == 0);
+    const bool extra = spread && (gw % 16 == 0);
+    int m = extra ? MP + gw / 16 : gw, mnext = extra ? gw : gw + NGW;
+    const int mend = spread ? MP : MV;
+    if (m >= MV) return;
+    p6_load(oa, xa, OUT, args, m, F.lane);
+    for (;; m = mnext, mnext += NGW) {
+        const bool hasn = mnext < mend;
+        if (hasn) p6_load(ob, xb, OUT, args, mnext, F.lane);
         float* yrow = m < MP ? F.out + O_YP + (size_t)m * DM : F.out + O_YS + (size_t)(m - MP) * DM;
         f32x4 v[8]; float s = 0.f;
 #pragma unroll
@@ -1197,9 +1292,9 @@
         GAS f32x4* yo = (GAS f32x4*)yrow + F.lane;
 #pragma unroll
         for (int j = 0; j < 8; ++j) __builtin_nontemporal_store(xa[j] + v[j] * rstd * gq[j], yo + 64 * j);
-        if (hasn) {
-#pragma unroll
-            for (int j = 0; j < 8; ++j) { oa[j] = ob[j]; xa[j] = xb[j]; } }
+        if (!hasn) break;
+#pragma unroll
+        for (int j = 0; j < 8; ++j) { oa[j] = ob[j]; xa[j] = xb[j]; }
     }
 }
 
@@ -1242,8 +1337,8 @@
         pg8::StaticOrder S; S.init(MP, SW, F.G, (int)blockIdx.x);
         EpiGlu E{(const bf16*)(F.ws + WS_Y), (const bf16*)(F.ws + WS_ZB), (bf16*)(F.ws + WS_AAB), args.in[20]};
         pg8::gemm_phase<EpiGlu, pg8::StaticOrder, true, true>(F.lds, g, S, E);
-        if (F.G > 128) { if ((int)blockIdx.x >= 128) sk_p3(F, args, (int)blockIdx.x - 128, F.G - 128); } else sk_p3(F, args, (int)blockIdx.x, F.G);
-        if (F.G == 256) { if ((int)blockIdx.x >= 128) p3_sample_ret(F, args, (int)blockIdx.x - 128, 128, 0, 768); else p3_sample_ret(F, args, (int)blockIdx.x, 128, 768, MS * NH); }
+        if (F.G > 128) { if ((int)blockIdx.x < 128) sk_p3(F, args, (int)blockIdx.x, 128); } else sk_p3(F, args, (int)blockIdx.x, F.G);
+        if (F.G == 256) { if ((int)blockIdx.x >= 128) p3_sample_ret(F, args, (int)blockIdx.x - 128, 128, 0, MS * NH); }
         else if (F.G > 128) { if ((int)blockIdx.x >= 128) p3_sample_ret(F, args, (int)blockIdx.x - 128, F.G - 128, 0, MS * NH); } else p3_sample_ret(F, args, (int)blockIdx.x, F.G, 0, MS * NH);
         if (BOTH(3)) GRID_BAR();
     }
@@ -1252,8 +1347,8 @@
         pg8::Gemm g{(const bf16*)(F.ws + WS_AAB), (const bf16*)(F.ws + WS_WPA), nullptr, nullptr, 2 * RW};
         pg8::StaticOrder S; S.init(MP, DM, F.G, (int)blockIdx.x);
         EpiMerge E{(const unsigned char*)(F.ws + WS_G8A), (const unsigned char*)(F.ws + WS_G8B), (bf16*)(F.ws + WS_MRG)};
+        pg8::gemm_phase<EpiMerge, pg8::StaticOrder, true, true>(F.lds, g, S, E);
         sk_p4(F);
-        pg8::gemm_phase<EpiMerge, pg8::StaticOrder, true, true>(F.lds, g, S, E);
         if (BOTH(4)) GRID_BAR();
     }
 
```

Result: faster. 598.2 us (-5.3%).
